# Optimization experiments

Hardware: AMD Instinct MI355X
Metric: run time of the kernel (lower is better)

Reference implementation:

```python
import math
import jax, jax.numpy as jnp
from jax import lax

D_MODEL = 2048
BATCH = 2
SEQ = 4096
DEPTH = 2

GRID_W = 64
CTX_LEN = 256
D_FF = 5504
N_MOD = 9
CHUNK = 128
A_WIDTH = 1024
A_GROUPS = 8
A_GROUP_DIM = A_WIDTH // A_GROUPS
B_WIDTH = 1024
B_HEAD_DIM = 64
B_HEADS = B_WIDTH // B_HEAD_DIM
DECAY_LORA = 96
ICL_LORA = 96
GATE_LORA = 256
C_HEADS = 8
C_HEAD_DIM = 64
C_WIDTH = C_HEADS * 2 * C_HEAD_DIM
BRANCH_W = 1024
N_BRANCH = 3
PROJ_SIZES = (A_WIDTH, A_WIDTH, 3 * B_WIDTH, GATE_LORA, 2 * DECAY_LORA, 2 * ICL_LORA, 3 * C_WIDTH, N_BRANCH * D_MODEL)
PROJ_W = sum(PROJ_SIZES)
ROPE_BASE = 10000.0
ROPE_AXIS_DIM = C_HEAD_DIM // 2
Q_BLOCK = 128
NORM_EPS = 1e-6
LN_X_EPS = 64e-5


def rms_norm(x, g, eps=NORM_EPS):
    x32 = x.astype(jnp.float32)
    y = x32 * lax.rsqrt(jnp.mean(x32 * x32, axis=-1, keepdims=True) + eps)
    return (y * g.astype(jnp.float32)).astype(x.dtype)


def modulate(h, shift, scale):
    return h * (1 + scale) + shift


def swiglu(h, w_in, w_out):
    gate, up = jnp.split(h @ w_in, 2, axis=-1)
    return (jax.nn.silu(gate) * up) @ w_out


def split_proj(p):
    out, start = [], 0
    for n in PROJ_SIZES:
        out.append(p[..., start:start + n])
        start += n
    return out


def conv3_centered(x, w):
    xp = jnp.pad(x, ((0, 0), (1, 1), (0, 0)))
    return xp[:, :-2] * w[0] + xp[:, 1:-1] * w[1] + xp[:, 2:] * w[2]


def rope_tables(n_tokens, dtype):
    rows = n_tokens // GRID_W
    row = jnp.repeat(jnp.arange(rows), GRID_W).astype(jnp.float32)
    col = jnp.tile(jnp.arange(GRID_W), rows).astype(jnp.float32)
    inv = 1.0 / (ROPE_BASE ** (jnp.arange(0, ROPE_AXIS_DIM, 2, dtype=jnp.float32) / ROPE_AXIS_DIM))
    ar, ac = row[:, None] * inv, col[:, None] * inv
    return tuple(t[:, None, None, :].astype(dtype) for t in (jnp.cos(ar), jnp.sin(ar), jnp.cos(ac), jnp.sin(ac)))


def _rotate(x, cos, sin):
    x1, x2 = jnp.split(x, 2, axis=-1)
    return jnp.concatenate([x1 * cos - x2 * sin, x2 * cos + x1 * sin], axis=-1)


def rope_2d(x, tabs):
    cr, sr, cc, sc = tabs
    return jnp.concatenate([_rotate(x[..., :ROPE_AXIS_DIM], cr, sr), _rotate(x[..., ROPE_AXIS_DIM:], cc, sc)], axis=-1)


def gmlp_branch(pu, pv, v_norm, ws, bs):
    bn, t, _ = pu.shape
    u = jax.nn.gelu(pu)
    v = rms_norm(jax.nn.gelu(pv).reshape(bn, t, A_GROUPS, A_GROUP_DIM), v_norm.reshape(A_GROUPS, A_GROUP_DIM))
    v = v.reshape(bn, t // CHUNK, CHUNK, A_GROUPS, A_GROUP_DIM)
    sv = jnp.einsum('gpq,bnqgc->bnpgc', ws, v) + bs.T[:, :, None]
    return u * sv.reshape(bn, t, A_WIDTH)


def rwkv_prep(p_rkv, p_w, p_a, conv_w, w0, w_up, a0, a_up, k_k, k_a):
    r, k, v = jnp.split(conv3_centered(p_rkv, conv_w), 3, axis=-1)
    bn, t, _ = r.shape
    f32 = jnp.float32
    heads = lambda z: z.astype(f32).reshape(z.shape[:-1] + (B_HEADS, B_HEAD_DIM))
    w_lo = w0 + jnp.einsum('btdr,drc->btdc', jnp.tanh(p_w.reshape(bn, t, 2, DECAY_LORA)), w_up)
    decay = jnp.exp(-jnp.exp(-jax.nn.softplus(-w_lo.astype(f32)) - 0.5))
    a = jax.nn.sigmoid((a0 + jnp.einsum('btdr,drc->btdc', p_a.reshape(bn, t, 2, ICL_LORA), a_up)).astype(f32))
    kk = heads(k * k_k)
    kk = kk * lax.rsqrt(jnp.sum(kk * kk, axis=-1, keepdims=True) + 1e-12)
    k_dir = k.astype(f32)[:, :, None, :] * (1 + (a - 1) * k_a.astype(f32))
    return (heads(r), heads(k_dir), heads(v), kk, heads(decay), heads(a))


def wkv7_scan(s0, decay, k, v, kk, a, r, reverse):
    seqs = (decay, k, v, kk, kk * a) + ((r,) if r is not None else ())
    xs = tuple(jnp.moveaxis(z, 1, 0) for z in seqs)

    def step(s, inp):
        w_t, k_t, v_t, kk_t, b_t = inp[:5]
        sa = jnp.einsum('bhvk,bhk->bhv', s, kk_t)
        s = s * w_t[:, :, None, :] - sa[..., None] * b_t[:, :, None, :] + v_t[..., None] * k_t[:, :, None, :]
        if r is None:
            return s, None
        return s, jnp.einsum('bhvk,bhk->bhv', s, inp[5])

    s, ys = lax.scan(step, s0, xs, reverse=reverse)
    return s, (None if r is None else jnp.moveaxis(ys, 0, 1))


def rwkv_bidirectional(prep_l, prep_c, ctx_out):
    r_l, kd_l, v_l, kk_l, dec_l, a_l = prep_l
    r_c, kd_c, v_c, kk_c, dec_c, a_c = prep_c
    s0 = jnp.zeros((r_l.shape[0], B_HEADS, B_HEAD_DIM, B_HEAD_DIM), jnp.float32)
    o_l, o_c = None, None
    for d in (0, 1):
        rev = d == 1
        s_c, yc_d = wkv7_scan(s0, dec_c[:, :, d], kd_c[:, :, d], v_c, kk_c, a_c[:, :, d], r_c if ctx_out else None, rev)
        _, yl_d = wkv7_scan(s_c, dec_l[:, :, d], kd_l[:, :, d], v_l, kk_l, a_l[:, :, d], r_l, rev)
        o_l = yl_d if o_l is None else o_l + yl_d
        if ctx_out:
            o_c = yc_d if o_c is None else o_c + yc_d
    return o_l, o_c


def rwkv_out(y, prep, p_g, g_up, ln_g, ln_b, r_k, out_dtype):
    r, k_dir, v = prep[0], prep[1], prep[2]
    mu = jnp.mean(y, axis=-1, keepdims=True)
    var = jnp.mean(jnp.square(y - mu), axis=-1, keepdims=True)
    y = (y - mu) * lax.rsqrt(var + LN_X_EPS) * ln_g.reshape(B_HEADS, B_HEAD_DIM) + ln_b.reshape(B_HEADS, B_HEAD_DIM)
    k_bar = 0.5 * (k_dir[:, :, 0] + k_dir[:, :, 1])
    y = y + jnp.sum(r * k_bar * r_k, axis=-1, keepdims=True) * v
    g = jax.nn.sigmoid(p_g) @ g_up
    bn, t = y.shape[:2]
    return y.reshape(bn, t, B_WIDTH).astype(out_dtype) * g


def diff_heads(p):
    q, k, v = jnp.split(p, 3, axis=-1)
    bn, t, _ = p.shape
    return (q.reshape(bn, t, C_HEADS, 2, C_HEAD_DIM), k.reshape(bn, t, C_HEADS, 2, C_HEAD_DIM),
            v.reshape(bn, t, C_HEADS, 2 * C_HEAD_DIM))


def diff_attn(q, k, v, lam):
    s = jnp.einsum('bqhjd,bkhjd->bhjqk', q, k).astype(jnp.float32) * (C_HEAD_DIM ** -0.5)
    p = jax.nn.softmax(s, axis=-1)
    attn = p[:, :, 0] - lam * p[:, :, 1]
    return jnp.einsum('bhqk,bkhe->bqhe', attn.astype(v.dtype), v)


def diff_post(o, subln, lam_init):
    return (rms_norm(o, subln) * (1.0 - lam_init)).reshape(o.shape[0], o.shape[1], C_WIDTH)


def gated_merge(ys, p_gate, b_gate, w_branch, w_out):
    gates = jnp.split(p_gate, N_BRANCH, axis=-1)
    z = jax.nn.sigmoid(gates[0] + b_gate[0]) * (ys[0] @ w_branch[0])
    for i in range(1, N_BRANCH):
        z = z + jax.nn.sigmoid(gates[i] + b_gate[i]) * (ys[i] @ w_branch[i])
    return z @ w_out


def token_mixer(h, hc, lp, lam_init, tabs, ctx_out):
    pl = split_proj(h @ lp['w_in'])
    pc = split_proj(hc @ lp['w_in'])
    ya = gmlp_branch(pl[0], pl[1], lp['gm_v_norm'], lp['gm_ws'], lp['gm_bs'])
    rw_args = (lp['rw_conv'], lp['rw_w0'], lp['rw_w_up'], lp['rw_a0'], lp['rw_a_up'], lp['rw_k_k'], lp['rw_k_a'])
    prep_l = rwkv_prep(pl[2], pl[4], pl[5], *rw_args)
    prep_c = rwkv_prep(pc[2], pc[4], pc[5], *rw_args)
    o_l, o_c = rwkv_bidirectional(prep_l, prep_c, ctx_out)
    out_args = (lp['rw_g_up'], lp['rw_ln_g'], lp['rw_ln_b'], lp['rw_r_k'])
    yb = rwkv_out(o_l, prep_l, pl[3], *out_args, h.dtype)
    lam_v = lp['da_lam'].astype(jnp.float32)
    lam = jnp.exp(jnp.sum(lam_v[0] * lam_v[1])) - jnp.exp(jnp.sum(lam_v[2] * lam_v[3])) + lam_init
    ql, kl, vl = diff_heads(pl[6])
    ql = rope_2d(rms_norm(ql, lp['da_q_norm']), tabs)
    kl = rope_2d(rms_norm(kl, lp['da_k_norm']), tabs)
    qc_raw, kc_raw, vc = diff_heads(pc[6])
    kc = rms_norm(kc_raw, lp['da_k_norm'])
    k_all = jnp.concatenate([kl, kc], axis=1)
    v_all = jnp.concatenate([vl, vc], axis=1)
    bn, t = h.shape[0], h.shape[1]
    nb = t // Q_BLOCK
    qb = jnp.moveaxis(ql.reshape(bn, nb, Q_BLOCK, C_HEADS, 2, C_HEAD_DIM), 1, 0)
    ob = lax.map(lambda qq: diff_attn(qq, k_all, v_all, lam), qb)
    o = jnp.moveaxis(ob, 0, 1).reshape(bn, t, C_HEADS, 2 * C_HEAD_DIM)
    yc = diff_post(o, lp['da_subln'], lam_init)
    y = gated_merge([ya, yb, yc], pl[7], lp['b_gate'], lp['w_branch'], lp['w_out'])
    if not ctx_out:
        return y, None
    ya_c = gmlp_branch(pc[0], pc[1], lp['gm_v_norm'], lp['gm_ws'], lp['gm_bs'])
    yb_c = rwkv_out(o_c, prep_c, pc[3], *out_args, hc.dtype)
    qc = rms_norm(qc_raw, lp['da_q_norm'])
    yc_c = diff_post(diff_attn(qc, kc, vc, lam), lp['da_subln'], lam_init)
    y_ctx = gated_merge([ya_c, yb_c, yc_c], pc[7], lp['b_gate'], lp['w_branch'], lp['w_out'])
    return y, y_ctx


def layer_forward(x, xc, mod, modc, lp, lam_init, tabs, last):
    ada = lambda m, j: m[..., j:j + 1, :]

    def half_ffn(z, m, i, w):
        hn = modulate(rms_norm(z, lp['norm_g'][i]), ada(m, 3 * i), ada(m, 3 * i + 1))
        return z + 0.5 * ada(m, 3 * i + 2) * swiglu(hn, lp['ffn_w_in'][w], lp['ffn_w_out'][w])

    x = half_ffn(x, mod, 0, 0)
    xc = half_ffn(xc, modc, 0, 0)
    h = modulate(rms_norm(x, lp['norm_g'][1]), ada(mod, 3), ada(mod, 4))
    hc = modulate(rms_norm(xc, lp['norm_g'][1]), ada(modc, 3), ada(modc, 4))
    y, yc = token_mixer(h, hc, lp, lam_init, tabs, ctx_out=not last)
    x = x + ada(mod, 5) * y
    x = half_ffn(x, mod, 2, 1)
    if not last:
        xc = xc + ada(modc, 5) * yc
        xc = half_ffn(xc, modc, 2, 1)
    return x, xc


def setup_inputs(seed: int = 0) -> dict:
    key = jax.random.key(seed)
    ks = jax.random.split(key, 32)
    nrm = lambda k, shape, s: jax.random.normal(k, shape, jnp.float32) * s
    L = DEPTH
    return {
        'x': nrm(ks[0], (BATCH, SEQ, D_MODEL), 1.0),
        'c': nrm(ks[1], (BATCH, D_MODEL), 1.0),
        'ctx': nrm(ks[2], (BATCH, CTX_LEN, D_MODEL), 1.0),
        'c_ctx': nrm(ks[3], (D_MODEL,), 1.0),
        'w_ada': nrm(ks[4], (L, D_MODEL, N_MOD * D_MODEL), 0.5 * D_MODEL ** -0.5),
        'b_ada': nrm(ks[5], (L, N_MOD * D_MODEL), 0.02),
        'norm_g': 1.0 + nrm(ks[6], (L, 3, D_MODEL), 0.02),
        'ffn_w_in': nrm(ks[7], (L, 2, D_MODEL, 2 * D_FF), D_MODEL ** -0.5),
        'ffn_w_out': nrm(ks[8], (L, 2, D_FF, D_MODEL), D_FF ** -0.5),
        'w_in': nrm(ks[9], (L, D_MODEL, PROJ_W), D_MODEL ** -0.5),
        'gm_v_norm': 1.0 + nrm(ks[10], (L, A_WIDTH), 0.02),
        'gm_ws': nrm(ks[11], (L, A_GROUPS, CHUNK, CHUNK), CHUNK ** -0.5),
        'gm_bs': 1.0 + nrm(ks[12], (L, A_GROUPS, CHUNK), 0.02),
        'rw_conv': nrm(ks[13], (L, 3, 3 * B_WIDTH), 0.3).at[:, 1].add(1.0),
        'rw_w0': nrm(ks[14], (L, 2, B_WIDTH), 0.5),
        'rw_w_up': nrm(ks[15], (L, 2, DECAY_LORA, B_WIDTH), DECAY_LORA ** -0.5),
        'rw_a0': nrm(ks[16], (L, 2, B_WIDTH), 0.5),
        'rw_a_up': nrm(ks[17], (L, 2, ICL_LORA, B_WIDTH), ICL_LORA ** -0.5),
        'rw_g_up': nrm(ks[18], (L, GATE_LORA, B_WIDTH), GATE_LORA ** -0.5),
        'rw_k_k': 1.0 + nrm(ks[19], (L, B_WIDTH), 0.1),
        'rw_k_a': 1.0 + nrm(ks[20], (L, B_WIDTH), 0.1),
        'rw_r_k': nrm(ks[21], (L, B_HEADS, B_HEAD_DIM), 0.1),
        'rw_ln_g': 1.0 + nrm(ks[22], (L, B_WIDTH), 0.02),
        'rw_ln_b': nrm(ks[23], (L, B_WIDTH), 0.02),
        'da_q_norm': 1.0 + nrm(ks[24], (L, C_HEAD_DIM), 0.02),
        'da_k_norm': 1.0 + nrm(ks[25], (L, C_HEAD_DIM), 0.02),
        'da_lam': nrm(ks[26], (L, 4, C_HEAD_DIM), 0.1),
        'da_subln': 1.0 + nrm(ks[27], (L, 2 * C_HEAD_DIM), 0.02),
        'w_branch': nrm(ks[28], (L, N_BRANCH, BRANCH_W, D_MODEL), BRANCH_W ** -0.5),
        'b_gate': nrm(ks[29], (L, N_BRANCH, D_MODEL), 0.02),
        'w_out': nrm(ks[30], (L, D_MODEL, D_MODEL), D_MODEL ** -0.5),
    }


def reference(x, c, ctx, c_ctx, w_ada, b_ada, norm_g, ffn_w_in, ffn_w_out, w_in, gm_v_norm, gm_ws, gm_bs,
              rw_conv, rw_w0, rw_w_up, rw_a0, rw_a_up, rw_g_up, rw_k_k, rw_k_a, rw_r_k, rw_ln_g, rw_ln_b,
              da_q_norm, da_k_norm, da_lam, da_subln, w_branch, b_gate, w_out):
    tabs = rope_tables(x.shape[1], x.dtype)
    xc = ctx
    for l in range(DEPTH):
        lp = dict(norm_g=norm_g[l], ffn_w_in=ffn_w_in[l], ffn_w_out=ffn_w_out[l], w_in=w_in[l],
                  gm_v_norm=gm_v_norm[l], gm_ws=gm_ws[l], gm_bs=gm_bs[l], rw_conv=rw_conv[l],
                  rw_w0=rw_w0[l], rw_w_up=rw_w_up[l], rw_a0=rw_a0[l], rw_a_up=rw_a_up[l], rw_g_up=rw_g_up[l],
                  rw_k_k=rw_k_k[l], rw_k_a=rw_k_a[l], rw_r_k=rw_r_k[l], rw_ln_g=rw_ln_g[l], rw_ln_b=rw_ln_b[l],
                  da_q_norm=da_q_norm[l], da_k_norm=da_k_norm[l], da_lam=da_lam[l], da_subln=da_subln[l],
                  w_branch=w_branch[l], b_gate=b_gate[l], w_out=w_out[l])
        mod = (jax.nn.silu(c) @ w_ada[l] + b_ada[l]).reshape(c.shape[0], N_MOD, D_MODEL)
        modc = (jax.nn.silu(c_ctx) @ w_ada[l] + b_ada[l]).reshape(N_MOD, D_MODEL)
        lam_init = 0.8 - 0.6 * math.exp(-0.3 * l)
        x, xc = layer_forward(x, xc, mod, modc, lp, lam_init, tabs, last=(l == DEPTH - 1))
    return x
```

## Files before the change

### kernel.hip

```cpp
#include <hip/hip_runtime.h>
#include <cstdio>
#include <cstdint>
namespace pg8 {
#define PG8_LAS __attribute__((address_space(3)))
typedef unsigned short bf16_t;
typedef short bf16x8 __attribute__((ext_vector_type(8)));
typedef float f32x4 __attribute__((ext_vector_type(4)));
typedef unsigned u32x4 __attribute__((ext_vector_type(4)));
constexpr int BM = 256, BK = 64, HALF = 128, HTB = HALF * BK * 2  , STAGE_BYTES = 8 * HTB, NXCD = 8, WGM = 8;

__host__ __device__ __forceinline__ int lds_byte(int r, int c) { const int st = (r >> 4) * 2 + (c >> 5), rr = r & 15, cc = c & 31, ob = rr * 64 + cc * 2; return st * 1024 + (ob ^ (((ob >> 9) & 1) << 5)); }
__host__ __device__ __forceinline__ void stage_rc(int b, int& R, int& C) { const int st = b / 1024, sb = b % 1024, swz = sb ^ (((sb >> 9) & 1) << 5); R = (st >> 1) * 16 + swz / 64; C = (st & 1) * 32 + (swz % 64) / 2; }
__host__ __device__ __forceinline__ int perm32(int rho) { const int n = rho >> 4, i = rho & 15; return 8 * (i >> 2) + 4 * n + (i & 3); }

struct Unit { int pm, pn, ks, kn, aux; };
struct Gemm { const bf16_t* A; const bf16_t* Bt; int M, N, K; };

struct StaticOrder {
    int nM, nN, nwg, G, c;
    __host__ __device__ void init(int M, int N, int G_, int c_) { nM = M / BM; nN = N / BM; nwg = nM * nN; G = G_; c = c_; }
    __host__ __device__ bool next(int i, Unit& u) const {
        const long L = (long)i * G + c; if (L >= nwg) return false;
        int wgid = (int)L; { const int q = nwg / NXCD, r = nwg % NXCD, xcd = wgid % NXCD, off = wgid / NXCD; wgid = (xcd < r ? xcd * (q + 1) : r * (q + 1) + (xcd - r) * q) + off; }
        const int nig = WGM * nN, gid = wgid / nig, fm = gid * WGM, gsz = (nM - fm) < WGM ? (nM - fm) : WGM;
        u.pm = fm + ((wgid % nig) % gsz); u.pn = (wgid % nig) / gsz; u.ks = 0; u.kn = 0; u.aux = 0; return true;
    }
    __device__ __forceinline__ void a_ready(const Unit&) const {}
    __device__ __forceinline__ void done(const Unit&) const {}
};

__device__ __forceinline__ unsigned cvt_pk_bf16(float lo, float hi) { unsigned r; asm volatile("v_cvt_pk_bf16_f32 %0, %1, %2" : "=v"(r) : "v"(lo), "v"(hi)); return r; }
typedef float f32x2 __attribute__((ext_vector_type(2)));
typedef unsigned u32x2 __attribute__((ext_vector_type(2)));
__device__ __forceinline__ float fsigmoid(float x) { return __builtin_amdgcn_rcpf(1.f + __expf(-x)); }
__device__ __forceinline__ float bflo(unsigned w) { return __builtin_bit_cast(float, w << 16); }
__device__ __forceinline__ float bfhi(unsigned w) { return __builtin_bit_cast(float, w & 0xffff0000u); }

struct EpiSwiglu {
    static constexpr bool PERM = true, AFTER_DRAIN = false;
    bf16_t* H; int ldh;
    __device__ __forceinline__ void operator()(const f32x4 (&acc)[2][2][4][2], const Unit& u, int wr, int wc, int fr, int fq) const {
        const int col0 = u.pn * HALF + wc * 32 + 8 * fq, row0 = u.pm * BM + wr * 64 + fr;
#pragma unroll
        for (int ai = 0; ai < 2; ++ai)
#pragma unroll
            for (int m = 0; m < 4; ++m) {
                const f32x4 g0 = acc[ai][0][m][0], g1 = acc[ai][0][m][1], u0 = acc[ai][1][m][0], u1 = acc[ai][1][m][1];
                float o[8];
#pragma unroll
                for (int e = 0; e < 4; ++e) { o[e] = g0[e] * fsigmoid(g0[e]) * u0[e]; o[4 + e] = g1[e] * fsigmoid(g1[e]) * u1[e]; }
                u32x4 w; w.x = cvt_pk_bf16(o[0], o[1]); w.y = cvt_pk_bf16(o[2], o[3]); w.z = cvt_pk_bf16(o[4], o[5]); w.w = cvt_pk_bf16(o[6], o[7]);
                *(u32x4*)(H + (size_t)(row0 + ai * HALF + m * 16) * ldh + col0) = w;
            }
    }
};

struct EpiResid {
    static constexpr bool PERM = true, AFTER_DRAIN = false;
    const float* xin; long din; float* out; long dout; const float* gvec; int gstride; float scale; int nlat_tiles, tiles_per_set; float* part; int nctx_rows;
    __device__ __forceinline__ void operator()(const f32x4 (&acc)[2][2][4][2], const Unit& u, int wr, int wc, int fr, int fq) const {
        const bool isctx = u.pm >= nlat_tiles;
        const int set = isctx ? 2 : (u.pm / tiles_per_set);
        const float* gv = gvec + (size_t)set * gstride;
        const int colb = u.pn * BM + wc * 32 + 8 * fq;
        const long rbase = (long)(u.pm * BM + wr * 64 + fr) * 2048 + colb;
        const float* xi = xin + rbase + (isctx ? din : 0L); float* xo = out + rbase + (isctx ? dout : 0L);
        f32x4 gg[2][2];
#pragma unroll
        for (int bj = 0; bj < 2; ++bj)
#pragma unroll
            for (int n = 0; n < 2; ++n) gg[bj][n] = *(const f32x4*)(gv + colb + bj * HALF + 4 * n) * scale;
        if (u.kn != 0) {
            float* pp = part + ((size_t)u.aux * (size_t)nctx_rows + (size_t)((u.pm - nlat_tiles) * BM + wr * 64 + fr)) * 2048 + colb;
#pragma unroll
            for (int ai = 0; ai < 2; ++ai)
#pragma unroll
                for (int m = 0; m < 4; ++m)
#pragma unroll
                    for (int bj = 0; bj < 2; ++bj)
#pragma unroll
                        for (int n = 0; n < 2; ++n) *(f32x4*)(pp + (size_t)(ai * HALF + m * 16) * 2048 + bj * HALF + 4 * n) = gg[bj][n] * acc[ai][bj][m][n];
            return;
        }
#pragma unroll
        for (int ai = 0; ai < 2; ++ai) {
            f32x4 xv[4][2][2];
#pragma unroll
            for (int m = 0; m < 4; ++m)
#pragma unroll
                for (int bj = 0; bj < 2; ++bj)
#pragma unroll
                    for (int n = 0; n < 2; ++n) xv[m][bj][n] = *(const f32x4*)(xi + (size_t)(ai * HALF + m * 16) * 2048 + bj * HALF + 4 * n);
#pragma unroll
            for (int m = 0; m < 4; ++m)
#pragma unroll
                for (int bj = 0; bj < 2; ++bj)
#pragma unroll
                    for (int n = 0; n < 2; ++n) *(f32x4*)(xo + (size_t)(ai * HALF + m * 16) * 2048 + bj * HALF + 4 * n) = xv[m][bj][n] + gg[bj][n] * acc[ai][bj][m][n];
        }
    }
};
struct SplitCtxOrder {
    int G, c, nlat_tiles, nctx_tiles, nsplit, ntk;
    __device__ __forceinline__ bool next(int i, Unit& u) const {
        const int e = i * G + c, nl = nlat_tiles * 8;
        if (e < nl) { u.pm = e >> 3; u.pn = e & 7; u.ks = 0; u.kn = 0; u.aux = 0; return true; }
        const int f = e - nl; if (f >= nctx_tiles * 8 * nsplit) return false;
        const int sp = f % nsplit, t = f / nsplit, np = ntk >> 1, p0 = sp * np / nsplit, p1 = (sp + 1) * np / nsplit;
        u.pm = nlat_tiles + (t >> 3); u.pn = t & 7; u.ks = 2 * p0; u.kn = 2 * (p1 - p0); u.aux = sp; return true;
    }
    __device__ __forceinline__ void a_ready(const Unit&) const {}
    __device__ __forceinline__ void done(const Unit&) const {}
};
struct LoraOrder : StaticOrder {
    __device__ __forceinline__ bool next(int i, Unit& u) const {
        if (!StaticOrder::next(i, u)) return false;
        const int sec = u.pn >> 2; int k4 = 4; asm volatile("" : "+s"(k4));
        u.ks = sec == 0 ? 0 : (sec <= 2 ? 4 : 8); u.kn = k4; return true;
    }
};

__device__ __forceinline__ float ftanh_e(float x) { return 1.f - 2.f * __builtin_amdgcn_rcpf(__expf(2.f * x) + 1.f); }
__device__ __forceinline__ float gelu_e(float x) { return 0.5f * x * (1.f + ftanh_e(0.7978845608f * (x + 0.044715f * x * x * x))); }
struct EpiProj {
    static constexpr bool PERM = true, AFTER_DRAIN = false;
    bf16_t* P; int ldp; bf16_t* ACT; bf16_t* QK; const float* qn; const float* kn; const float* rope; int nlat_rows, tseq;
    __device__ __forceinline__ void operator()(const f32x4 (&acc)[2][2][4][2], const Unit& u, int wr, int wc, int fr, int fq) const {
        const int pn = u.pn, row0 = u.pm * BM + wr * 64 + fr;
        if (pn >= 23 && pn <= 30) {
            const bool isq = pn <= 26; const int gi = (pn - 23) * 4 + wc;
            const float* gain = isq ? qn : kn;
            f32x4 gg[2][2];
#pragma unroll
            for (int bj = 0; bj < 2; ++bj)
#pragma unroll
                for (int n = 0; n < 2; ++n) gg[bj][n] = *(const f32x4*)(gain + bj * 32 + n * 16 + 4 * fq);
            const float qs = isq ? 0.18033688011112042f : 1.f;
#pragma unroll
            for (int ai = 0; ai < 2; ++ai)
#pragma unroll
                for (int m = 0; m < 4; ++m) {
                    const int row = row0 + ai * HALF + m * 16;
                    f32x4 x[2][2]; float ss = 0.f;
#pragma unroll
                    for (int bj = 0; bj < 2; ++bj)
#pragma unroll
                        for (int n = 0; n < 2; ++n) { x[bj][n] = acc[ai][bj][m][n]; ss += (x[bj][n][0] * x[bj][n][0] + x[bj][n][1] * x[bj][n][1]) + (x[bj][n][2] * x[bj][n][2] + x[bj][n][3] * x[bj][n][3]); }
                    ss += __shfl_xor(ss, 16); ss += __shfl_xor(ss, 32);
                    const float rinv = __builtin_amdgcn_rsqf(ss * (1.f / 64.f) + 1e-6f);
#pragma unroll
                    for (int bj = 0; bj < 2; ++bj)
#pragma unroll
                        for (int n = 0; n < 2; ++n) x[bj][n] = x[bj][n] * rinv * gg[bj][n];
                    if (row < nlat_rows) { const int t = row & (tseq - 1);
#pragma unroll
                        for (int bj = 0; bj < 2; ++bj) { const int p = bj == 0 ? (t >> 6) : (t & 63);
                            const f32x4 cs0 = *(const f32x4*)(rope + (p * 16 + 4 * fq) * 2), cs1 = *(const f32x4*)(rope + (p * 16 + 4 * fq) * 2 + 4);
                            const f32x4 c = {cs0[0], cs0[2], cs1[0], cs1[2]}, s = {cs0[1], cs0[3], cs1[1], cs1[3]};
                            const f32x4 a = x[bj][0], b2 = x[bj][1];
                            x[bj][0] = a * c - b2 * s; x[bj][1] = b2 * c + a * s; } }
                    bf16_t* dst = QK + (size_t)row * 2048 + gi * 64 + 8 * fq;
#pragma unroll
                    for (int bj = 0; bj < 2; ++bj) { const f32x4 v0 = x[bj][0] * qs, v1 = x[bj][1] * qs;
                        u32x4 w; w.x = cvt_pk_bf16(v0[0], v0[1]); w.y = cvt_pk_bf16(v0[2], v0[3]); w.z = cvt_pk_bf16(v1[0], v1[1]); w.w = cvt_pk_bf16(v1[2], v1[3]);
                        *(u32x4*)(dst + bj * 32) = w; }
                }
            return;
        }
        if (pn >= 20 && pn <= 22) {
#pragma unroll
            for (int bj = 0; bj < 2; ++bj) {
                const int cc = bj * HALF + wc * 32 + 8 * fq;
                int dcol, fn;
                if (pn == 20) { dcol = cc; fn = 1; }
                else if (pn == 21) { if (cc < 96) { dcol = 256 + cc; fn = 2; } else if (cc < 192) { dcol = 384 + (cc - 96); fn = 2; } else { dcol = 512 + (cc - 192); fn = 0; } }
                else { if (cc < 32) { dcol = 576 + cc; fn = 0; } else if (cc < 128) { dcol = 640 + (cc - 32); fn = 0; } else { dcol = -1; fn = 0; } }
                if (dcol < 0) continue;
#pragma unroll
                for (int ai = 0; ai < 2; ++ai)
#pragma unroll
                    for (int m = 0; m < 4; ++m) {
                        f32x4 v0 = acc[ai][bj][m][0], v1 = acc[ai][bj][m][1];
                        if (fn != 0) {
#pragma unroll
                            for (int e = 0; e < 4; ++e) { v0[e] = fn == 1 ? fsigmoid(v0[e]) : ftanh_e(v0[e]); v1[e] = fn == 1 ? fsigmoid(v1[e]) : ftanh_e(v1[e]); } }
                        u32x4 w; w.x = cvt_pk_bf16(v0[0], v0[1]); w.y = cvt_pk_bf16(v0[2], v0[3]); w.z = cvt_pk_bf16(v1[0], v1[1]); w.w = cvt_pk_bf16(v1[2], v1[3]);
                        *(u32x4*)(ACT + (size_t)(row0 + ai * HALF + m * 16) * 768 + dcol) = w;
                    }
            }
            return;
        }
        const bool dogelu = pn < 8;
        const int col0 = pn * BM + wc * 32 + 8 * fq;
#pragma unroll
        for (int ai = 0; ai < 2; ++ai)
#pragma unroll
            for (int m = 0; m < 4; ++m) {
                bf16_t* rowp = P + (size_t)(row0 + ai * HALF + m * 16) * ldp + col0;
#pragma unroll
                for (int bj = 0; bj < 2; ++bj) {
                    f32x4 v0 = acc[ai][bj][m][0], v1 = acc[ai][bj][m][1];
                    if (dogelu) {
#pragma unroll
                        for (int e = 0; e < 4; ++e) { v0[e] = gelu_e(v0[e]); v1[e] = gelu_e(v1[e]); } }
                    u32x4 w; w.x = cvt_pk_bf16(v0[0], v0[1]); w.y = cvt_pk_bf16(v0[2], v0[3]); w.z = cvt_pk_bf16(v1[0], v1[1]); w.w = cvt_pk_bf16(v1[2], v1[3]);
                    *(u32x4*)(rowp + bj * HALF) = w;
                }
            }
    }
};

struct EpiLora {
    static constexpr bool PERM = true, AFTER_DRAIN = false;
    float* LO; const float* w0; const float* a0;
    __device__ __forceinline__ void operator()(const f32x4 (&acc)[2][2][4][2], const Unit& u, int wr, int wc, int fr, int fq) const {
        const int sec = u.pn >> 2;
        const int col0 = u.pn * BM + wc * 32 + 8 * fq, row0 = u.pm * BM + wr * 64 + fr, c0 = col0 - sec * 1024;
        const float* bp = (sec <= 2 ? w0 + (sec <= 1 ? 0 : 1024) : a0 + (sec - 3) * 1024) + c0;
#pragma unroll
        for (int ai = 0; ai < 2; ++ai)
#pragma unroll
            for (int m = 0; m < 4; ++m) {
                float* rowp = LO + (size_t)(row0 + ai * HALF + m * 16) * 5120 + col0;
#pragma unroll
                for (int bj = 0; bj < 2; ++bj)
#pragma unroll
                    for (int n = 0; n < 2; ++n) {
                        f32x4 v = acc[ai][bj][m][n];
                        if (sec >= 1) { v = v + *(const f32x4*)(bp + bj * HALF + 4 * n);
#pragma unroll
                            for (int e = 0; e < 4; ++e) { const float s = fsigmoid(v[e]); v[e] = (sec <= 2) ? __expf(-0.60653066f * s) : s; }
                        }
                        *(f32x4*)(rowp + bj * HALF + 4 * n) = v;
                    }
                asm volatile("" ::: "memory");
            }
    }
};

struct EpiMerge {
    static constexpr bool PERM = true, AFTER_DRAIN = false;
    const bf16_t* pgate; int ldp;
    const float* bgate;
    float* ZF; bf16_t* Z; int mtiles;
    __device__ __forceinline__ void operator()(const f32x4 (&acc)[2][2][4][2], const Unit& u, int wr, int wc, int fr, int fq) const {
        const int br = u.pn >> 3, pn = u.pn & 7, pm = u.pm - mtiles * br;
        const int col0 = pn * BM + wc * 32 + 8 * fq, row0 = pm * BM + wr * 64 + fr;
        f32x4 bb[2][2];
#pragma unroll
        for (int bj = 0; bj < 2; ++bj)
#pragma unroll
            for (int n = 0; n < 2; ++n) bb[bj][n] = *(const f32x4*)(bgate + br * 2048 + col0 + bj * HALF + 4 * n);
#pragma unroll
        for (int ai = 0; ai < 2; ++ai)
#pragma unroll
            for (int mp = 0; mp < 2; ++mp) {
                u32x4 pg[2][2]; f32x4 zf[2][2][2];
#pragma unroll
                for (int mm = 0; mm < 2; ++mm)
#pragma unroll
                    for (int bj = 0; bj < 2; ++bj) { const size_t row = (size_t)(row0 + ai * HALF + (2 * mp + mm) * 16);
                        pg[mm][bj] = *(const u32x4*)(pgate + row * ldp + br * 2048 + col0 + bj * HALF);
                        if (br >= 1) { zf[mm][bj][0] = *(const f32x4*)(ZF + row * 2048 + col0 + bj * HALF); zf[mm][bj][1] = *(const f32x4*)(ZF + row * 2048 + col0 + bj * HALF + 4); } }
#pragma unroll
                for (int mm = 0; mm < 2; ++mm)
#pragma unroll
                    for (int bj = 0; bj < 2; ++bj) { const int m = 2 * mp + mm; const size_t row = (size_t)(row0 + ai * HALF + m * 16); const u32x4 q = pg[mm][bj];
                        f32x4 g0, g1;
                        g0[0] = bflo(q.x); g0[1] = bfhi(q.x); g0[2] = bflo(q.y); g0[3] = bfhi(q.y); g1[0] = bflo(q.z); g1[1] = bfhi(q.z); g1[2] = bflo(q.w); g1[3] = bfhi(q.w);
                        g0 = g0 + bb[bj][0]; g1 = g1 + bb[bj][1];
                        f32x4 v0, v1;
#pragma unroll
                        for (int e = 0; e < 4; ++e) { v0[e] = fsigmoid(g0[e]) * acc[ai][bj][m][0][e]; v1[e] = fsigmoid(g1[e]) * acc[ai][bj][m][1][e]; }
                        float* zp = ZF + row * 2048 + col0 + bj * HALF;
                        if (br >= 1) { v0 = v0 + zf[mm][bj][0]; v1 = v1 + zf[mm][bj][1]; }
                        if (br <= 1) { *(f32x4*)zp = v0; *(f32x4*)(zp + 4) = v1; }
                        else { u32x4 w; w.x = cvt_pk_bf16(v0[0], v0[1]); w.y = cvt_pk_bf16(v0[2], v0[3]); w.z = cvt_pk_bf16(v1[0], v1[1]); w.w = cvt_pk_bf16(v1[2], v1[3]);
                            *(u32x4*)(Z + row * 2048 + col0 + bj * HALF) = w; } }
            }
    }
};
struct MergeOrder {
    int G, c, mtiles, mactive;
    __device__ __forceinline__ bool next(int i, Unit& u) const {
        const int t = (i / 3) * G + c, br = i % 3; if (t >= mactive * 8) return false;
        u.pm = (t >> 3) + mtiles * br; u.pn = (t & 7) + 8 * br; u.ks = 0; u.kn = 0; u.aux = 0; return true;
    }
    __device__ __forceinline__ void a_ready(const Unit&) const {}
    __device__ __forceinline__ void done(const Unit&) const {}
};

template <class Epi, class Sched, bool ALIGN_EPI = false, bool SP2 = false>
__device__ __forceinline__ void gemm_phase(PG8_LAS unsigned char* lds, const Gemm g, const Sched& S, const Epi& E) {
    const int tid = threadIdx.x, wid = __builtin_amdgcn_readfirstlane(tid >> 6), lane = tid & 63, wr = wid >> 2, wc = wid & 3, fr = lane & 15, fq = lane >> 4;
    const int K = g.K, nt = K / BK;
    unsigned voffA[2], voffB[2];
#pragma unroll
    for (int i = 0; i < 2; ++i) { int R, C; stage_rc(tid * 16 + i * 8192, R, C); const int Rb = Epi::PERM ? ((R & ~31) + perm32(R & 31)) : R;
        voffA[i] = (unsigned)(R * K + C) * 2u; voffB[i] = (unsigned)(Rb * K + C) * 2u; }
    const size_t kstep = (size_t)(BK * 2);
    const size_t hstep = (size_t)HALF * K * 2;
    const size_t tstep = 2 * hstep;
    const unsigned ldsw = (unsigned)wid * 1024u;
    const int aoff = lds_byte(wr * 64 + fr, fq * 8), boff = lds_byte(wc * 32 + fr, fq * 8);
#define PG8_SA(b, h) (((b) * 2 + (h)) * HTB)
#define PG8_SB(b, h) ((4 + (b) * 2 + (h)) * HTB)
#define PG8_STAGE(bufoff, gbase, voff) do { _Pragma("unroll") for (int _i = 0; _i < 2; ++_i) \
        __builtin_amdgcn_global_load_lds((const unsigned*)((const char*)(gbase) + (voff)[_i]), (PG8_LAS unsigned*)(lds + (bufoff) + ldsw + _i * 8192), 16, 0, 0); } while (0)
#define PG8_LDA(dst, b, h) do { _Pragma("unroll") for (int m = 0; m < 4; ++m) _Pragma("unroll") for (int k = 0; k < 2; ++k) dst[m][k] = *(const PG8_LAS bf16x8*)(lds + PG8_SA(b, h) + aoff + m * 2048 + k * 1024); } while (0)
#define PG8_LDB(dst, b, h) do { _Pragma("unroll") for (int n = 0; n < 2; ++n) _Pragma("unroll") for (int k = 0; k < 2; ++k) dst[n][k] = *(const PG8_LAS bf16x8*)(lds + PG8_SB(b, h) + boff + n * 2048 + k * 1024); } while (0)
#define PG8_MMA(ai, bj, At, Bt) do { __builtin_amdgcn_s_setprio(1); _Pragma("unroll") for (int m = 0; m < 4; ++m) _Pragma("unroll") for (int n = 0; n < 2; ++n) _Pragma("unroll") for (int k = 0; k < 2; ++k) \
        acc[ai][bj][m][n] = __builtin_amdgcn_mfma_f32_16x16x32_bf16(Bt[n][k], At[m][k], acc[ai][bj][m][n], 0, 0, 0); __builtin_amdgcn_s_setprio(0); } while (0)
#define PG8_WAIT_V(n) asm volatile("s_waitcnt vmcnt(" #n ")" ::: "memory")
#define PG8_WAIT_L(n) asm volatile("s_waitcnt lgkmcnt(" #n ")" ::: "memory")
#define PG8_BAR __builtin_amdgcn_s_barrier()
#define PG8_SCHED __builtin_amdgcn_sched_barrier(0)
    Unit cur, nxt; int ui = 0;
    if (!S.next(0, cur)) return;
    f32x4 acc[2][2][4][2];
#pragma unroll
    for (int a = 0; a < 2; ++a)
#pragma unroll
        for (int b = 0; b < 2; ++b)
#pragma unroll
            for (int m = 0; m < 4; ++m)
#pragma unroll
                for (int n = 0; n < 2; ++n) acc[a][b][m][n] = (f32x4){0.f, 0.f, 0.f, 0.f};
    bf16x8 At[4][2], B0[2][2], B1[2][2];
    const char* cA = (const char*)g.A + (size_t)cur.pm * tstep + (size_t)cur.ks * kstep; const char* cB = (const char*)g.Bt + (size_t)cur.pn * tstep + (size_t)cur.ks * kstep;
    int ntc = cur.kn ? cur.kn : nt;
    S.a_ready(cur);
    if constexpr (SP2) {
        PG8_STAGE(PG8_SB(0, 0), cB, voffB); PG8_STAGE(PG8_SB(0, 1), cB + hstep, voffB); PG8_STAGE(PG8_SA(0, 0), cA, voffA); PG8_STAGE(PG8_SA(0, 1), cA + hstep, voffA);
        if (wr == 1) PG8_BAR;
        PG8_WAIT_V(2); PG8_BAR;
        PG8_STAGE(PG8_SB(1, 0), cB + kstep, voffB); PG8_STAGE(PG8_SA(1, 0), cA + kstep, voffA); PG8_STAGE(PG8_SB(1, 1), cB + hstep + kstep, voffB);
        PG8_WAIT_V(6); PG8_BAR;
    } else {
        PG8_STAGE(PG8_SB(0, 0), cB, voffB); PG8_STAGE(PG8_SA(0, 0), cA, voffA); PG8_STAGE(PG8_SB(0, 1), cB + hstep, voffB); PG8_STAGE(PG8_SA(0, 1), cA + hstep, voffA);
        if (wr == 1) PG8_BAR;
        PG8_WAIT_V(4); PG8_BAR;
        PG8_STAGE(PG8_SB(1, 0), cB + kstep, voffB); PG8_STAGE(PG8_SA(1, 0), cA + kstep, voffA); PG8_STAGE(PG8_SB(1, 1), cB + hstep + kstep, voffB);
        PG8_WAIT_V(6); PG8_BAR;
    }
    for (;;) {
        const bool has_next = S.next(ui + 1, nxt);
        const char* nA = has_next ? (const char*)g.A + (size_t)nxt.pm * tstep + (size_t)nxt.ks * kstep : cA; const char* nB = has_next ? (const char*)g.Bt + (size_t)nxt.pn * tstep + (size_t)nxt.ks * kstep : cB;
        for (int t = 0; t < ntc; t += 2) {
            const bool last = (t == ntc - 2);
            const char* a1 = cA + (size_t)(t + 1) * kstep;
            const char* a2 = last ? nA : cA + (size_t)(t + 2) * kstep; const char* b2 = last ? nB : cB + (size_t)(t + 2) * kstep;
            const char* a3 = a2 + kstep; const char* b3 = b2 + kstep;
            if (last && has_next) S.a_ready(nxt);
            if constexpr (SP2) {
            PG8_LDB(B0, 0, 0); PG8_LDB(B1, 0, 1); PG8_SCHED; PG8_LDA(At, 0, 0); PG8_STAGE(PG8_SA(1, 1), a1 + hstep, voffA);
            PG8_WAIT_V(8); PG8_WAIT_L(0); PG8_BAR; PG8_MMA(0, 0, At, B0); PG8_MMA(0, 1, At, B1); PG8_BAR; PG8_SCHED;
            PG8_LDA(At, 0, 1); PG8_STAGE(PG8_SB(0, 0), b2, voffB); PG8_STAGE(PG8_SB(0, 1), b2 + hstep, voffB); PG8_STAGE(PG8_SA(0, 0), a2, voffA);
            PG8_WAIT_V(8); PG8_WAIT_L(0); PG8_BAR; PG8_MMA(1, 0, At, B0); PG8_MMA(1, 1, At, B1); PG8_BAR; PG8_SCHED;
            PG8_LDB(B0, 1, 0); PG8_LDB(B1, 1, 1); PG8_SCHED; PG8_LDA(At, 1, 0); PG8_STAGE(PG8_SA(0, 1), a2 + hstep, voffA);
            PG8_WAIT_V(8); PG8_WAIT_L(0); PG8_BAR; PG8_MMA(0, 0, At, B0); PG8_MMA(0, 1, At, B1); PG8_BAR; PG8_SCHED;
            PG8_LDA(At, 1, 1); PG8_STAGE(PG8_SB(1, 0), b3, voffB); PG8_STAGE(PG8_SB(1, 1), b3 + hstep, voffB); PG8_STAGE(PG8_SA(1, 0), a3, voffA);
            PG8_WAIT_V(8); PG8_WAIT_L(0); PG8_BAR; PG8_MMA(1, 0, At, B0); PG8_MMA(1, 1, At, B1); PG8_BAR; PG8_SCHED;
            } else {
            PG8_LDB(B0, 0, 0); PG8_SCHED; PG8_LDA(At, 0, 0); PG8_STAGE(PG8_SA(1, 1), a1 + hstep, voffA);
            PG8_WAIT_L(8); PG8_BAR; PG8_WAIT_L(0); PG8_MMA(0, 0, At, B0); PG8_BAR; PG8_SCHED;
            PG8_LDB(B1, 0, 1); PG8_STAGE(PG8_SB(0, 0), b2, voffB);
            PG8_BAR; PG8_WAIT_L(0); PG8_MMA(0, 1, At, B1); PG8_BAR;
            PG8_LDA(At, 0, 1); PG8_STAGE(PG8_SA(0, 0), a2, voffA);
            PG8_BAR; PG8_WAIT_L(0); PG8_MMA(1, 0, At, B0); PG8_BAR; PG8_SCHED;
            PG8_STAGE(PG8_SB(0, 1), b2 + hstep, voffB);
            PG8_WAIT_V(6); PG8_BAR; PG8_MMA(1, 1, At, B1); PG8_BAR;
            PG8_LDB(B0, 1, 0); PG8_SCHED; PG8_LDA(At, 1, 0); PG8_STAGE(PG8_SA(0, 1), a2 + hstep, voffA);
            PG8_WAIT_L(8); PG8_BAR; PG8_WAIT_L(0); PG8_MMA(0, 0, At, B0); PG8_BAR; PG8_SCHED;
            PG8_LDB(B1, 1, 1); PG8_STAGE(PG8_SB(1, 0), b3, voffB);
            PG8_BAR; PG8_WAIT_L(0); PG8_MMA(0, 1, At, B1); PG8_BAR;
            PG8_LDA(At, 1, 1); PG8_STAGE(PG8_SA(1, 0), a3, voffA);
            PG8_BAR; PG8_WAIT_L(0); PG8_MMA(1, 0, At, B0); PG8_BAR; PG8_SCHED;
            PG8_STAGE(PG8_SB(1, 1), b3 + hstep, voffB);
            PG8_WAIT_V(6); PG8_BAR; PG8_MMA(1, 1, At, B1); PG8_BAR;
            }
        }
        if constexpr (ALIGN_EPI) { if (wr == 0) PG8_BAR; }
        if constexpr (!Epi::AFTER_DRAIN) { E(acc, cur, wr, wc, fr, fq); S.done(cur); }
        if (!has_next) break;
#pragma unroll
        for (int a = 0; a < 2; ++a)
#pragma unroll
            for (int b = 0; b < 2; ++b)
#pragma unroll
                for (int m = 0; m < 4; ++m)
#pragma unroll
                    for (int n = 0; n < 2; ++n) acc[a][b][m][n] = (f32x4){0.f, 0.f, 0.f, 0.f};
        cur = nxt; cA = nA; cB = nB; ++ui; ntc = cur.kn ? cur.kn : nt;
        if constexpr (ALIGN_EPI) { if (wr == 1) PG8_BAR; }
    }
    PG8_WAIT_V(0);
    if constexpr (!ALIGN_EPI) { if (wr == 0) PG8_BAR; }
    PG8_BAR;
    if constexpr (Epi::AFTER_DRAIN) { E.fused(acc, cur, wr, wc, fr, fq, lds, wid, lane); S.done(cur); }
#undef PG8_SA
#undef PG8_SB
#undef PG8_STAGE
#undef PG8_LDA
#undef PG8_LDB
#undef PG8_MMA
#undef PG8_WAIT_V
#undef PG8_WAIT_L
#undef PG8_BAR
#undef PG8_SCHED
}
}

constexpr int NWAVES = 8, NTHR = NWAVES * 64;
constexpr int DM = 2048, FF = 5504, FF2 = 2 * FF, NLAT = 8192, NCTX = 512, MT = NLAT + NCTX, TSEQ = 4096, TCTX = 256;
constexpr int PROJ = 14976, PROJP = 15104;
constexpr int P_U = 0, P_V = 1024, P_RKV = 2048, P_G = 5120, P_W = 5376, P_A = 5568, P_QKV = 5760, P_GATE = 8832;
constexpr int P_V2 = 31 * 256, P_GATE2 = 35 * 256;
constexpr int ACTW = 768, LOW = 5120;
constexpr int NLAYER = 2, NMOD = 9;

constexpr size_t MiB = 1u << 20;
constexpr size_t al(size_t x) { return (x + MiB - 1) / MiB * MiB; }
constexpr size_t WS_CTL = 0, CTL_ZERO_BYTES = 1 * MiB;
constexpr size_t WS_MODS = 1 * MiB;
constexpr size_t WS_ROPE = WS_MODS + al((size_t)NLAYER * 3 * NMOD * DM * 4);
constexpr size_t WS_WF1 = WS_ROPE + MiB;
constexpr size_t SZ_WF1 = (size_t)FF2 * DM * 2;
constexpr size_t WS_WF2 = WS_WF1 + al(4 * SZ_WF1);
constexpr size_t SZ_WF2 = (size_t)DM * FF * 2;
constexpr size_t WS_WIN = WS_WF2 + al(4 * SZ_WF2);
constexpr size_t SZ_WIN = (size_t)PROJP * DM * 2;
constexpr size_t WS_WLO = WS_WIN + al(2 * SZ_WIN);
constexpr size_t SZ_WLO = (size_t)LOW * ACTW * 2;
constexpr size_t WS_WBR = WS_WLO + al(2 * SZ_WLO);
constexpr size_t SZ_WBR = (size_t)3 * DM * 1024 * 2;
constexpr size_t WS_WOUT = WS_WBR + al(2 * SZ_WBR);
constexpr size_t SZ_WOUT = (size_t)DM * DM * 2;
constexpr size_t WS_XS = WS_WOUT + al(2 * SZ_WOUT);
constexpr size_t WS_XN = WS_XS + al((size_t)MT * DM * 4);
constexpr size_t WS_P = WS_XN + al((size_t)MT * DM * 2);
constexpr size_t WS_R1 = WS_P + al((size_t)MT * PROJP * 2);
constexpr size_t WS_ACT = WS_R1 + al((size_t)MT * LOW * 4);
constexpr size_t WS_RKVK = WS_ACT + al((size_t)MT * ACTW * 2);
constexpr size_t WS_QK = WS_RKVK + al((size_t)MT * 4096 * 2);
constexpr size_t WS_YS = WS_QK + al((size_t)MT * DM * 2);
constexpr size_t WS_Y3 = WS_YS + al((size_t)2 * MT * 1024 * 4);
constexpr size_t WS_OJ = WS_Y3 + al((size_t)3 * MT * 1024 * 2);
constexpr size_t WS_PART = WS_OJ + al((size_t)2 * MT * 1024 * 4);
constexpr size_t WS_END = WS_PART + al((size_t)16 * NCTX * DM * 4);

constexpr int CW_TMO = 0, CW_CODE = 1, CW_BAR = 4096;

constexpr int RING_BYTES = 131072, LDSCTL_OFF = RING_BYTES, MISC_OFF = LDSCTL_OFF + 320, LDS_BYTES = 147456;

#define GAS __attribute__((address_space(1)))
#define LAS __attribute__((address_space(3)))
typedef unsigned short bf16;
typedef unsigned v4u __attribute__((ext_vector_type(4)));
typedef unsigned v2u __attribute__((ext_vector_type(2)));
typedef float f32x4 __attribute__((ext_vector_type(4)));
typedef short bf16x8 __attribute__((ext_vector_type(8)));
typedef GAS unsigned gu32;
#define RLX_AGENT __ATOMIC_RELAXED, __HIP_MEMORY_SCOPE_AGENT
__device__ __forceinline__ unsigned f2bf(float f) { unsigned u = __builtin_bit_cast(unsigned, f); return (u + 0x7fffu + ((u >> 16) & 1u)) >> 16; }
__device__ __forceinline__ unsigned pk2(float lo, float hi) { return f2bf(lo) | (f2bf(hi) << 16); }
__device__ __forceinline__ float bflo(unsigned w) { return __builtin_bit_cast(float, w << 16); }
__device__ __forceinline__ float bfhi(unsigned w) { return __builtin_bit_cast(float, w & 0xffff0000u); }
__device__ __forceinline__ float bf1(bf16 h) { return __builtin_bit_cast(float, (unsigned)h << 16); }
__device__ __forceinline__ void unpack8(const v4u w, float (&f)[8]) { f[0] = bflo(w.x); f[1] = bfhi(w.x); f[2] = bflo(w.y); f[3] = bfhi(w.y); f[4] = bflo(w.z); f[5] = bfhi(w.z); f[6] = bflo(w.w); f[7] = bfhi(w.w); }
__device__ __forceinline__ v4u pack8(const float (&f)[8]) { v4u w; w.x = pk2(f[0], f[1]); w.y = pk2(f[2], f[3]); w.z = pk2(f[4], f[5]); w.w = pk2(f[6], f[7]); return w; }
__device__ __forceinline__ float fsigm(float x) { return __builtin_amdgcn_rcpf(1.f + __expf(-x)); }
__device__ __forceinline__ float ftanh(float x) { return 1.f - 2.f * __builtin_amdgcn_rcpf(__expf(2.f * x) + 1.f); }
__device__ __forceinline__ float gelu_t(float x) { return 0.5f * x * (1.f + ftanh(0.7978845608f * (x + 0.044715f * x * x * x))); }
__device__ __forceinline__ float wave_sum(float v) {
#pragma unroll
    for (int o = 1; o < 64; o <<= 1) v += __shfl_xor(v, o);
    return v;
}
#define XB_TMO      128
#define XB_XCNT(j)  (256  + 64 * (j))
#define XB_XSUB(j)  (1280 + 64 * (j))
#define XB_XGEN(j)  (2304 + 64 * (j))
#define XB_TOP      3328
#define XB_TOPGEN   3392
#define XCD_BAR_WORDS 3456
#define XB_SPIN_CAP (1u << 18)

__device__ __forceinline__ unsigned xb_ld(unsigned* p)              { return __hip_atomic_load(p, __ATOMIC_RELAXED, __HIP_MEMORY_SCOPE_AGENT); }
__device__ __forceinline__ unsigned xb_add(unsigned* p, unsigned v) { return __hip_atomic_fetch_add(p, v, __ATOMIC_RELAXED, __HIP_MEMORY_SCOPE_AGENT); }
__device__ __forceinline__ unsigned xb_xcc_id() { return (unsigned)__builtin_amdgcn_s_getreg((3 << 11) | 20) & 0xFu; }
#define XB_SPIN(cond, bar) do { unsigned _sp = 0; while (cond) { __builtin_amdgcn_s_sleep(1); \
    if ((++_sp & 255u) == 0u) { if (xb_ld(&(bar)[XB_TMO])) break; if (_sp > XB_SPIN_CAP) { atomicAdd(&(bar)[XB_TMO], 1u); break; } } } } while (0)

struct XcdBarrier {
    unsigned* bar; unsigned x;
    volatile LAS unsigned* st;
};

__device__ __forceinline__ XcdBarrier xcd_barrier_post(unsigned* bar, volatile LAS unsigned* st) {
    XcdBarrier b; b.bar = bar; b.x = xb_xcc_id(); b.st = st;
    if (threadIdx.x == 0) (void)xb_add(&bar[XB_XCNT(b.x)], 1u);
    return b;
}
__device__ __forceinline__ void xcd_barrier_complete(unsigned* bar, unsigned x, unsigned& nloc, unsigned& nx) {
    const unsigned G = gridDim.x * gridDim.y * gridDim.z;
    unsigned sum, cnt, mine, sp = 0u;
    for (;;) {
        sum = 0u; cnt = 0u; mine = 0u;
#pragma unroll
        for (unsigned j = 0; j < 16; ++j) { const unsigned c = xb_ld(&bar[XB_XCNT(j)]); sum += c; cnt += (c > 0u) ? 1u : 0u; mine = (j == x) ? c : mine; }
        if (sum == G) break;
        __builtin_amdgcn_s_sleep(1);
        if ((++sp & 255u) == 0u) { if (xb_ld(&bar[XB_TMO])) break; if (sp > XB_SPIN_CAP) { atomicAdd(&bar[XB_TMO], 1u); break; } }
    }
    nloc = mine > 0u ? mine : 1u; nx = cnt > 0u ? cnt : 1u;
}

__device__ __forceinline__ void xcd_barrier(const XcdBarrier& b) {
    asm volatile("s_waitcnt vmcnt(0)" ::: "memory");
    __syncthreads();
    if (threadIdx.x == 0) {
        unsigned* bar = b.bar;
        __builtin_amdgcn_s_waitcnt(0);
        unsigned nloc = b.st[0], nx = b.st[1];
        if (nloc == 0u) { xcd_barrier_complete(bar, b.x, nloc, nx); b.st[0] = nloc; b.st[1] = nx; }
        const unsigned old = xb_add(&bar[XB_XSUB(b.x)], 1u);
        const unsigned gen = old / nloc;
        if (old + 1u == (gen + 1u) * nloc) {
            __builtin_amdgcn_fence(__ATOMIC_RELEASE, "agent");
            asm volatile("s_waitcnt vmcnt(0)" ::: "memory");
            const unsigned og = xb_add(&bar[XB_TOP], 1u);
            const unsigned tg = og / nx;
            if (og + 1u == (tg + 1u) * nx) xb_add(&bar[XB_TOPGEN], 1u);
            else XB_SPIN(xb_ld(&bar[XB_TOPGEN]) == tg, bar);
            __builtin_amdgcn_fence(__ATOMIC_ACQUIRE, "agent");
            xb_add(&bar[XB_XGEN(b.x)], 1u);
            asm volatile("s_waitcnt vmcnt(0)" ::: "memory");
        } else {
            XB_SPIN(xb_ld(&bar[XB_XGEN(b.x)]) == gen, bar);
            __builtin_amdgcn_fence(__ATOMIC_ACQUIRE, "agent");
            asm volatile("s_waitcnt vmcnt(0)" ::: "memory");
        }
    }
    __syncthreads();
}

struct Args { const float* in[31]; float* out; unsigned char* ws; int ph_lo, ph_hi; };
enum In { I_X = 0, I_C, I_CTX, I_CCTX, I_WADA, I_BADA, I_NORMG, I_FFNIN, I_FFNOUT, I_WIN, I_GMVN, I_GMWS, I_GMBS, I_CONV, I_W0, I_WUP, I_A0, I_AUP, I_GUP, I_KK, I_KA, I_RK, I_LNG, I_LNB,
          I_QN, I_KN, I_LAM, I_SUBLN, I_WBR, I_BGATE, I_WOUT };

__device__ __forceinline__ void ph_ada(const Args& a, int l, LAS unsigned char* lds, int tid, int vcu, int G) {
    LAS float* sc = (LAS float*)lds;
    LAS float* red = sc + 3 * 2048;
    const float* c = a.in[I_C]; const float* cc = a.in[I_CCTX];
    for (int i = tid; i < 3 * 2048; i += NTHR) { const float x = i < 4096 ? c[i] : cc[i - 4096]; sc[i] = x * fsigm(x); }
    __syncthreads();
    const int lane = tid & 63, wave = tid >> 6;
    float* mods = (float*)(a.ws + WS_MODS);
    for (int u = vcu; u < 288; u += G) {
        const int jc = u, j = jc * 64 + lane;
        const float* W = a.in[I_WADA] + (size_t)l * 2048 * 18432 + j;
        float s0 = 0.f, s1 = 0.f, s2 = 0.f;
        const int k0 = wave * 256;
#pragma unroll 8
        for (int k = 0; k < 256; ++k) { const float w = W[(size_t)(k0 + k) * 18432]; s0 += sc[k0 + k] * w; s1 += sc[2048 + k0 + k] * w; s2 += sc[4096 + k0 + k] * w; }
        red[(wave * 3 + 0) * 64 + lane] = s0; red[(wave * 3 + 1) * 64 + lane] = s1; red[(wave * 3 + 2) * 64 + lane] = s2;
        __syncthreads();
        if (wave < 3) { float s = a.in[I_BADA][(size_t)l * 18432 + j];
#pragma unroll
            for (int w8 = 0; w8 < 8; ++w8) s += red[(w8 * 3 + wave) * 64 + lane];
            mods[(size_t)(l * 3 + wave) * 18432 + j] = s; }
        __syncthreads();
    }
}
__device__ __forceinline__ void transpose_item(const float* W, int N, int sc0, bf16* WT, int Kd, int nd0, int k0, LAS float* scr, int lane, bool permq = false) {
    if (sc0 >= 0) {
#pragma unroll 8
        for (int i = 0; i < 32; ++i) { const int kk = 2 * i + (lane >> 5); scr[kk * 33 + (lane & 31)] = W[(size_t)(k0 + kk) * N + sc0 + (lane & 31)]; }
    } else {
#pragma unroll 8
        for (int i = 0; i < 32; ++i) { const int kk = 2 * i + (lane >> 5); scr[kk * 33 + (lane & 31)] = 0.f; }
    }
    asm volatile("s_waitcnt lgkmcnt(0)" ::: "memory");
    const int c = lane & 7;
#pragma unroll
    for (int j = 0; j < 4; ++j) { const int n = (lane >> 3) + 8 * j;
        const int ns = permq ? (((n & 7) < 4) ? 4 * (n >> 3) + (n & 7) : 16 + 4 * (n >> 3) + (n & 7) - 4) : n;
        const LAS float* s = scr + (8 * c) * 33 + ns;
        v4u o; o.x = pk2(s[0 * 33], s[1 * 33]); o.y = pk2(s[2 * 33], s[3 * 33]); o.z = pk2(s[4 * 33], s[5 * 33]); o.w = pk2(s[6 * 33], s[7 * 33]);
        *(GAS v4u*)(WT + (size_t)(nd0 + n) * Kd + k0 + 8 * c) = o; }
    asm volatile("s_waitcnt lgkmcnt(0)" ::: "memory");
}
__device__ __forceinline__ void ph_weights(const Args& a, int l, LAS unsigned char* lds, int tid, int vcu, int G) {
    const int lane = tid & 63, wave = tid >> 6;
    LAS float* scr = (LAS float*)(lds + wave * 16384);
    const int gw = vcu * NWAVES + wave, NGW = G * NWAVES;
    constexpr int I_F1 = 32 * (FF2 / 32), I_F2 = (FF / 64) * (DM / 32), I_IN = 32 * (PROJP / 32), I_BR = 16 * (DM / 32), I_WO = 32 * (DM / 32);
    constexpr int NITEMS = 2 * I_F1 + 2 * I_F2 + I_IN + 3 * I_BR + I_WO;
    unsigned char* ws = a.ws;
    for (int it = gw; it < NITEMS; it += NGW) {
        int r = it;
        if (r < 2 * I_F1) { const int mi = l * 2 + r / I_F1, q = r % I_F1, nb = q % (FF2 / 32), kb = q / (FF2 / 32), nd0 = 32 * nb, pn = nd0 >> 8, rr = nd0 & 255;
            const int sc0 = rr < 128 ? pn * 128 + rr : FF + pn * 128 + (rr - 128);
            transpose_item(a.in[I_FFNIN] + (size_t)mi * DM * FF2, FF2, sc0, (bf16*)(ws + WS_WF1 + (size_t)mi * SZ_WF1), DM, nd0, 64 * kb, scr, lane); continue; }
        r -= 2 * I_F1;
        if (r < 2 * I_F2) { const int mi = l * 2 + r / I_F2, q = r % I_F2, nb = q % (DM / 32), kb = q / (DM / 32);
            transpose_item(a.in[I_FFNOUT] + (size_t)mi * FF * DM, DM, 32 * nb, (bf16*)(ws + WS_WF2 + (size_t)mi * SZ_WF2), FF, 32 * nb, 64 * kb, scr, lane); continue; }
        r -= 2 * I_F2;
        if (r < I_IN) { const int mi = l, q = r, nb = q % (PROJP / 32), kb = q / (PROJP / 32), nd0 = 32 * nb, T = nd0 >> 8, cc = nd0 & 255;
            int sc0; bool pq = false;
            if (T <= 21) sc0 = nd0;
            else if (T == 22) sc0 = cc < 128 ? nd0 : -1;
            else if (T <= 30) { sc0 = P_QKV + ((T - 23) * 4 + ((cc >> 5) & 3)) * 64 + (cc >> 7) * 32; pq = true; }
            else if (T <= 34) sc0 = P_QKV + 2048 + (nd0 - 31 * 256);
            else sc0 = P_GATE + (nd0 - 35 * 256);
            transpose_item(a.in[I_WIN] + (size_t)mi * DM * PROJ, PROJ, sc0, (bf16*)(ws + WS_WIN + (size_t)mi * SZ_WIN), DM, nd0, 64 * kb, scr, lane, pq); continue; }
        r -= I_IN;
        if (r < 3 * I_BR) { const int mi = l * 3 + r / I_BR, q = r % I_BR, nb = q % (DM / 32), kb = q / (DM / 32);
            transpose_item(a.in[I_WBR] + (size_t)mi * 1024 * DM, DM, 32 * nb, (bf16*)(ws + WS_WBR + (size_t)mi * ((size_t)DM * 1024 * 2)), 1024, 32 * nb, 64 * kb, scr, lane); continue; }
        r -= 3 * I_BR;
        { const int mi = l, q = r, nb = q % (DM / 32), kb = q / (DM / 32);
            transpose_item(a.in[I_WOUT] + (size_t)mi * DM * DM, DM, 32 * nb, (bf16*)(ws + WS_WOUT + (size_t)mi * SZ_WOUT), DM, 32 * nb, 64 * kb, scr, lane); }
    }
}
__device__ __forceinline__ void ph_small(const Args& a, int tid, int vcu, int G) {
    unsigned char* ws = a.ws;
    const int gt = vcu * NTHR + tid, NGT = G * NTHR;
    for (int i = gt; i < NLAYER * LOW * (ACTW / 8); i += NGT) {
        const int l = i / (LOW * (ACTW / 8)), q = i % (LOW * (ACTW / 8)), n = q / (ACTW / 8), k0 = (q % (ACTW / 8)) * 8, sec = n >> 10, cc = n & 1023;
        float f[8];
#pragma unroll
        for (int e = 0; e < 8; ++e) { const int k = k0 + e; float v = 0.f;
            if (sec == 0) { if (k < 256) v = a.in[I_GUP][((size_t)l * 256 + k) * 1024 + cc]; }
            else if (sec <= 2) { const int d = sec - 1, kb = 256 + 128 * d; if (k >= kb && k < kb + 96) v = a.in[I_WUP][((size_t)(l * 2 + d) * 96 + (k - kb)) * 1024 + cc]; }
            else { const int d = sec - 3, kb = 512 + 128 * d; if (k >= kb && k < kb + 96) v = a.in[I_AUP][((size_t)(l * 2 + d) * 96 + (k - kb)) * 1024 + cc]; }
            f[e] = v; }
        *(GAS v4u*)((bf16*)(ws + WS_WLO) + ((size_t)l * LOW + n) * ACTW + k0) = pack8(f);
    }
    for (int i = gt; i < 64 * 16; i += NGT) { const int p = i >> 4, ii = i & 15;
        const float inv = exp2f(-(float)(2 * ii) * (1.f / 32.f) * 13.287712379549449f);
        const float rev = (float)p * inv * 0.15915494309189535f;
        float* rt = (float*)(ws + WS_ROPE) + 2 * i; rt[0] = __builtin_amdgcn_cosf(rev); rt[1] = __builtin_amdgcn_sinf(rev); }
}

__device__ __forceinline__ void norm_row_store(f32x4 (&v)[8], int m, const float* gain, const float* mods, int si, bf16* XN, int lane) {
    float ss = 0.f;
#pragma unroll
    for (int j = 0; j < 8; ++j) ss += (v[j].x * v[j].x + v[j].y * v[j].y) + (v[j].z * v[j].z + v[j].w * v[j].w);
    const float rinv = 1.f / sqrtf(wave_sum(ss) * (1.f / DM) + 1e-6f);
    const int set = m < TSEQ ? 0 : (m < NLAT ? 1 : 2);
    const float* sh = mods + (size_t)(set * NMOD + si) * DM; const float* scl = sh + DM;
#pragma unroll
    for (int j = 0; j < 8; ++j) { const int col = 4 * lane + 256 * j;
        const f32x4 g = *(const GAS f32x4*)(gain + col), s1 = *(const GAS f32x4*)(scl + col), s0 = *(const GAS f32x4*)(sh + col);
        const f32x4 o = (v[j] * rinv * g) * (s1 + 1.f) + s0;
        v2u w; w.x = pk2(o.x, o.y); w.y = pk2(o.z, o.w);
        *(GAS v2u*)(XN + (size_t)m * DM + col) = w; }
}
__device__ __forceinline__ void ph_norm(const float* xl, const float* xc, const float* gain, const float* mods  , int si, bf16* XN, float* xs_out, const float* part, int nsplit, int nrows, int gw, int NGW, int lane) {
    for (int m = gw; m < NLAT; m += 2 * NGW) {
        const int m2 = m + NGW; const bool two = m2 < NLAT;
        f32x4 v[8], u[8];
#pragma unroll
        for (int j = 0; j < 8; ++j) v[j] = *(const GAS f32x4*)(xl + (size_t)m * DM + 4 * lane + 256 * j);
        if (two) {
#pragma unroll
            for (int j = 0; j < 8; ++j) u[j] = *(const GAS f32x4*)(xl + (size_t)m2 * DM + 4 * lane + 256 * j); }
        norm_row_store(v, m, gain, mods, si, XN, lane);
        if (two) norm_row_store(u, m2, gain, mods, si, XN, lane);
    }
    if (nrows > NLAT && (gw & 3) == 0) for (int r = gw >> 2; r < NCTX; r += NGW >> 2) {
        const int m = NLAT + r;
        f32x4 v[8];
#pragma unroll
        for (int j = 0; j < 8; ++j) v[j] = *(const GAS f32x4*)(xc + (size_t)r * DM + 4 * lane + 256 * j);
        if (part != nullptr)
#pragma nounroll
        for (int s = 0; s < nsplit; s += 2) {
            f32x4 p[2][8];
#pragma unroll
            for (int q = 0; q < 2; ++q)
#pragma unroll
                for (int j = 0; j < 8; ++j) p[q][j] = *(const GAS f32x4*)(part + ((size_t)(s + q) * NCTX + r) * DM + 4 * lane + 256 * j);
#pragma unroll
            for (int q = 0; q < 2; ++q)
#pragma unroll
                for (int j = 0; j < 8; ++j) v[j] = v[j] + p[q][j]; }
#pragma unroll
        for (int j = 0; j < 8; ++j) *(GAS f32x4*)(xs_out + (size_t)m * DM + 4 * lane + 256 * j) = v[j];
        norm_row_store(v, m, gain, mods, si, XN, lane);
    }
}

struct RkvkItem { v4u x[3][3]; int m, c0; bool hp, hn; };
__device__ __forceinline__ void rkvk_load(RkvkItem& it, const bf16* P, int i) {
    const int m = i >> 7, c0 = (i & 127) * 8; it.m = m; it.c0 = c0;
    const int t = m < NLAT ? (m & (TSEQ - 1)) : ((m - NLAT) & (TCTX - 1)), tl = m < NLAT ? TSEQ : TCTX;
    it.hp = t > 0; it.hn = t < tl - 1;
#pragma unroll
    for (int sec = 0; sec < 3; ++sec) { const bf16* pc = P + (size_t)m * PROJP + P_RKV + sec * 1024 + c0;
        it.x[sec][1] = *(const GAS v4u*)pc;
        it.x[sec][0] = it.hp ? *(const GAS v4u*)(pc - PROJP) : (v4u){0u, 0u, 0u, 0u};
        it.x[sec][2] = it.hn ? *(const GAS v4u*)(pc + PROJP) : (v4u){0u, 0u, 0u, 0u}; }
}
__device__ __forceinline__ void rkvk_finish(const RkvkItem& it, bf16* RK, const float* cw, const float* kkw) {
    const int c0 = it.c0; float rkv[3][8];
#pragma unroll
    for (int sec = 0; sec < 3; ++sec) { const int col = sec * 1024 + c0; float x0[8], x1[8], x2[8];
        unpack8(it.x[sec][0], x0); unpack8(it.x[sec][1], x1); unpack8(it.x[sec][2], x2);
#pragma unroll
        for (int e = 0; e < 8; ++e) rkv[sec][e] = x1[e] * cw[3072 + col + e] + x0[e] * cw[col + e] + x2[e] * cw[2 * 3072 + col + e]; }
    float kk8[8]; float ss = 0.f;
#pragma unroll
    for (int e = 0; e < 8; ++e) { kk8[e] = rkv[1][e] * kkw[c0 + e]; ss += kk8[e] * kk8[e]; }
    ss += __shfl_xor(ss, 1); ss += __shfl_xor(ss, 2); ss += __shfl_xor(ss, 4);
    const float rinv = 1.f / sqrtf(ss + 1e-12f);
    GAS v4u* dst = (GAS v4u*)(RK + (size_t)it.m * 4096 + c0 * 4);
#pragma unroll
    for (int j = 0; j < 4; ++j) { v4u o; o.x = pk2(rkv[0][2 * j], rkv[1][2 * j]); o.y = pk2(rkv[2][2 * j], kk8[2 * j] * rinv); o.z = pk2(rkv[0][2 * j + 1], rkv[1][2 * j + 1]); o.w = pk2(rkv[2][2 * j + 1], kk8[2 * j + 1] * rinv); dst[j] = o; }
}
__device__ __forceinline__ void ph_e1(const Args& a, int l, int gt, int NGT) {
    const bf16* P = (const bf16*)(a.ws + WS_P); bf16* RK = (bf16*)(a.ws + WS_RKVK);
    const float* cw = a.in[I_CONV] + (size_t)l * 3 * 3072; const float* kkw = a.in[I_KK] + l * 1024;
    constexpr int NI = MT * 128;
    for (int i = gt; i < NI; i += 2 * NGT) {
        RkvkItem A, B; const bool two = i + NGT < NI;
        rkvk_load(A, P, i); if (two) rkvk_load(B, P, i + NGT);
        rkvk_finish(A, RK, cw, kkw); if (two) rkvk_finish(B, RK, cw, kkw);
    }
}

__device__ __forceinline__ void ph_gmlp(const Args& a, int l, LAS unsigned char* lds, int tid, int vcu, int G) {
    constexpr int VP = 136;
    LAS bf16* vnT = (LAS bf16*)lds;
    const bf16* P = (const bf16*)(a.ws + WS_P); bf16* YA = (bf16*)(a.ws + WS_Y3);
    const float* vng = a.in[I_GMVN] + l * 1024; const float* wsm = a.in[I_GMWS] + (size_t)l * 8 * 128 * 128; const float* bs = a.in[I_GMBS] + l * 8 * 128;
    const int lane = tid & 63, w = tid >> 6, fr = lane & 15, fq = lane >> 4;
    for (int u = vcu; u < (MT / 128) * 8; u += G) {
        const int n = u >> 3, g = u & 7, m0 = n * 128;
        { const int q = tid >> 2, qt = tid & 3; const bf16* src = P + (size_t)(m0 + q) * PROJP + P_V + g * 128 + qt * 32;
            float v[32]; float ss = 0.f;
#pragma unroll
            for (int j = 0; j < 4; ++j) { float f[8]; unpack8(*(const GAS v4u*)(src + 8 * j), f);
#pragma unroll
                for (int e = 0; e < 8; ++e) { const float x = f[e]; v[8 * j + e] = x; ss += x * x; } }
            ss += __shfl_xor(ss, 1); ss += __shfl_xor(ss, 2);
            const float rinv = 1.f / sqrtf(ss * (1.f / 128.f) + 1e-6f);
#pragma unroll
            for (int e = 0; e < 32; ++e) { const int c = qt * 32 + e; vnT[c * VP + q] = (bf16)f2bf(v[e] * rinv * vng[g * 128 + c]); } }
        __syncthreads();
        pg8::f32x4 acc[8];
#pragma unroll
        for (int cb = 0; cb < 8; ++cb) acc[cb] = (pg8::f32x4){0.f, 0.f, 0.f, 0.f};
#pragma unroll
        for (int ks = 0; ks < 4; ++ks) {
            const float* wr = wsm + ((size_t)g * 128 + 16 * w + fr) * 128 + ks * 32 + 8 * fq;
            const f32x4 w0 = *(const GAS f32x4*)wr, w1 = *(const GAS f32x4*)(wr + 4);
            v4u aw; aw.x = pk2(w0.x, w0.y); aw.y = pk2(w0.z, w0.w); aw.z = pk2(w1.x, w1.y); aw.w = pk2(w1.z, w1.w);
            const bf16x8 af = __builtin_bit_cast(bf16x8, aw);
#pragma unroll
            for (int cb = 0; cb < 8; ++cb) { const bf16x8 bfr = *(const LAS bf16x8*)(vnT + (cb * 16 + fr) * VP + ks * 32 + 8 * fq);
                acc[cb] = __builtin_amdgcn_mfma_f32_16x16x32_bf16(af, bfr, acc[cb], 0, 0, 0); }
        }
#pragma unroll
        for (int cb = 0; cb < 8; ++cb)
#pragma unroll
            for (int i = 0; i < 4; ++i) { const int p = 16 * w + 4 * fq + i, c = cb * 16 + fr;
                const float pu = bf1(P[(size_t)(m0 + p) * PROJP + P_U + g * 128 + c]);
                YA[(size_t)(m0 + p) * 1024 + g * 128 + c] = (bf16)f2bf(pu * (acc[cb][i] + bs[g * 128 + p])); }
        __syncthreads();
    }
}

namespace att {
using bf16x8 = __attribute__((ext_vector_type(8))) short;
using s16x4  = __attribute__((ext_vector_type(4))) short;
using f32x16 = __attribute__((ext_vector_type(16))) float;
using u32x4  = __attribute__((ext_vector_type(4))) unsigned;
constexpr int NW = 8, QBLK = 32, KVBLK = 64;
constexpr float THRL = 11.5f;
constexpr int SHM_V = KVBLK * 128 * 2, SHM_K = KVBLK * 64 * 2, SHM_ATTN = 2 * SHM_V + 2 * SHM_K + NW * 64 * 4;
#define KSWZ(row, colB) ((row) * 128 + ((colB) ^ ((((row) >> 1) & 7) << 4)))
#define SBAR() __builtin_amdgcn_sched_barrier(0)
__device__ __forceinline__ int crow(int r, int hi) { return (r & 3) + 8 * (r >> 2) + 4 * hi; }
__device__ __forceinline__ unsigned cvtpk(float lo, float hi) { unsigned r; asm volatile("v_cvt_pk_bf16_f32 %0, %1, %2" : "=v"(r) : "v"(lo), "v"(hi)); return r; }
__device__ __forceinline__ void partialSM(f32x16& p0, f32x16& p1, float& m_reg, float& mn, float& alpha) {
  float pmax = p0[0];
#pragma unroll
  for (int r = 1; r < 16; ++r) pmax = fmaxf(pmax, p0[r]);
#pragma unroll
  for (int r = 0; r < 16; ++r) pmax = fmaxf(pmax, p1[r]);
  { auto rr = __builtin_amdgcn_permlane32_swap(__float_as_uint(pmax), __float_as_uint(pmax), false, false);
    pmax = fmaxf(__uint_as_float(rr[0]), __uint_as_float(rr[1])); }
  if (__builtin_expect(__all(pmax - m_reg <= THRL), 1)) { mn = m_reg; alpha = 1.f; }
  else { mn = fmaxf(m_reg, pmax); alpha = __builtin_amdgcn_exp2f(m_reg - mn); m_reg = mn; }
#pragma unroll
  for (int r = 0; r < 16; ++r) p0[r] = p0[r] - mn;
#pragma unroll
  for (int r = 0; r < 16; ++r) p1[r] = p1[r] - mn;
#pragma unroll
  for (int r = 0; r < 16; ++r) p0[r] = __builtin_amdgcn_exp2f(p0[r]);
}
__device__ __forceinline__ void finishSM(f32x16& p0, f32x16& p1, float alpha, float& l_reg, bf16x8& pa0, bf16x8& pa1, bf16x8& pa2, bf16x8& pa3) {
#pragma unroll
  for (int r = 0; r < 16; ++r) p1[r] = __builtin_amdgcn_exp2f(p1[r]);
  float ps = 0;
#pragma unroll
  for (int r = 0; r < 16; ++r) ps += p0[r];
#pragma unroll
  for (int r = 0; r < 16; ++r) ps += p1[r];
  { auto rr = __builtin_amdgcn_permlane32_swap(__float_as_uint(ps), __float_as_uint(ps), false, false);
    ps = __uint_as_float(rr[0]) + __uint_as_float(rr[1]); }
  l_reg = l_reg * alpha + ps;
#define PK4(P, BASE, OUT) do { unsigned a0 = cvtpk(P[BASE + 0], P[BASE + 1]), a1 = cvtpk(P[BASE + 2], P[BASE + 3]);   \
    unsigned b0 = cvtpk(P[BASE + 4], P[BASE + 5]), b1 = cvtpk(P[BASE + 6], P[BASE + 7]);                              \
    auto r0 = __builtin_amdgcn_permlane32_swap(a0, b0, false, false); auto r1 = __builtin_amdgcn_permlane32_swap(a1, b1, false, false); \
    u32x4 w = {r0[0], r1[0], r0[1], r1[1]}; OUT = *reinterpret_cast<bf16x8*>(&w); } while (0)
  PK4(p0, 0, pa0); PK4(p0, 8, pa1); PK4(p1, 0, pa2); PK4(p1, 8, pa3);
#undef PK4
}
__device__ __forceinline__ void qkt(f32x16& p0, f32x16& p1, const unsigned short* Ks, const bf16x8* qr, int r32, int hi) {
  p0 = f32x16{}; p1 = f32x16{};
#pragma unroll
  for (int d0 = 0; d0 < 4; ++d0) { int cb = (d0 * 16 + hi * 8) * 2;
    bf16x8 b0 = *reinterpret_cast<const bf16x8*>((const char*)Ks + KSWZ(r32, cb));
    bf16x8 b1 = *reinterpret_cast<const bf16x8*>((const char*)Ks + KSWZ(32 + r32, cb));
    p0 = __builtin_amdgcn_mfma_f32_32x32x16_bf16(b0, qr[d0], p0, 0, 0, 0);
    p1 = __builtin_amdgcn_mfma_f32_32x32x16_bf16(b1, qr[d0], p1, 0, 0, 0); }
}
__device__ __forceinline__ int v_st(int k, int c) { const int kk = (k & ~0xC) | ((k & 4) << 1) | ((k & 8) >> 1); return ((kk >> 3) * 4 + (c >> 5)) * 512 + ((kk & 7) * 32 + (c & 31)) * 2; }
__device__ __forceinline__ int v_rd_base(int lane) { return ((lane & 3) << 3) | (((lane >> 2) & 3) << 6) | (((lane >> 4) & 1) << 5) | (((lane >> 5) & 1) << 8); }
constexpr int v_rd_off(int d0, int ks, int half) { return d0 * 512 + ks * 4096 + half * 2048; }
template <int OFF> __device__ __forceinline__ s16x4 tr_read(int vb) {
  s16x4 r; asm volatile("ds_read_b64_tr_b16 %0, %1 offset:%2" : "=&v"(r) : "v"(vb), "i"(OFF) : "memory"); return r;
}
template <int D0> __device__ __forceinline__ void pv_one(f32x16& od, int vb, bf16x8 pa0, bf16x8 pa1, bf16x8 pa2, bf16x8 pa3) {
  const s16x4 l0 = tr_read<v_rd_off(D0, 0, 0)>(vb), h0 = tr_read<v_rd_off(D0, 0, 1)>(vb), l1 = tr_read<v_rd_off(D0, 1, 0)>(vb), h1 = tr_read<v_rd_off(D0, 1, 1)>(vb);
  const s16x4 l2 = tr_read<v_rd_off(D0, 2, 0)>(vb), h2 = tr_read<v_rd_off(D0, 2, 1)>(vb), l3 = tr_read<v_rd_off(D0, 3, 0)>(vb), h3 = tr_read<v_rd_off(D0, 3, 1)>(vb);
  asm volatile("s_waitcnt lgkmcnt(0)" ::: "memory"); SBAR();
#define PK(L, H) (bf16x8){L[0], L[1], L[2], L[3], H[0], H[1], H[2], H[3]}
  od = __builtin_amdgcn_mfma_f32_32x32x16_bf16(pa0, PK(l0, h0), od, 0, 0, 0);
  od = __builtin_amdgcn_mfma_f32_32x32x16_bf16(pa1, PK(l1, h1), od, 0, 0, 0);
  od = __builtin_amdgcn_mfma_f32_32x32x16_bf16(pa2, PK(l2, h2), od, 0, 0, 0);
  od = __builtin_amdgcn_mfma_f32_32x32x16_bf16(pa3, PK(l3, h3), od, 0, 0, 0);
#undef PK
}
__device__ __forceinline__ void pv_d0(f32x16* o, int vb, bf16x8 pa0, bf16x8 pa1, bf16x8 pa2, bf16x8 pa3) {
  pv_one<0>(o[0], vb, pa0, pa1, pa2, pa3); pv_one<1>(o[1], vb, pa0, pa1, pa2, pa3); pv_one<2>(o[2], vb, pa0, pa1, pa2, pa3); pv_one<3>(o[3], vb, pa0, pa1, pa2, pa3);
}
__device__ __forceinline__ void attn_unit(const unsigned short* __restrict__ Qb, const unsigned short* __restrict__ Kb, const unsigned short* __restrict__ Vb,
                                          float* __restrict__ Ob, int NT, int ntl, int klat, int kctx, char* lds) {
  constexpr int LDQ = 2048, LDKK = 2048, LDV = 15104, LDO = 1024;
  const int tid = threadIdx.x, wid = tid >> 6, lane = tid & 63, r32 = lane & 31, hi = lane >> 5;
  unsigned short* V_lds = (unsigned short*)lds; unsigned short* K_lds = (unsigned short*)(lds + 2 * SHM_V);
  float* ws = (float*)(lds + 2 * SHM_V + 2 * SHM_K) + wid * 64; float* li_l = ws; float* al_l = ws + 32;
  float m_reg = -1e30f, l_reg = 0; f32x16 o[4] = {}; bf16x8 qr[4];
  const unsigned short* Qw = Qb + (long)(wid * QBLK + r32) * LDQ + hi * 8;
#pragma unroll
  for (int d0 = 0; d0 < 4; ++d0) qr[d0] = *reinterpret_cast<const bf16x8*>(Qw + d0 * 16);
  const int sr = tid >> 4, sc = (tid & 15) * 8, vst0 = v_st(sr, sc), vst1 = v_st(32 + sr, sc);
  const int kr = tid >> 3, kc = (tid & 7) * 8, kst = KSWZ(kr, kc * 2);
  const int vb0 = (int)(uintptr_t)V_lds + v_rd_base(lane);
  struct { bf16x8 vs0, vs1, ks0; } sr_[2];
#define KROW(t) ((t) < ntl ? klat + 64 * (t) : kctx + 64 * ((t) - ntl))
#define SLOAD(i, t) do { const long k0_ = KROW(t); sr_[i].vs0 = *reinterpret_cast<const bf16x8*>(&Vb[(k0_ + sr) * LDV + sc]); sr_[i].vs1 = *reinterpret_cast<const bf16x8*>(&Vb[(k0_ + 32 + sr) * LDV + sc]); \
    sr_[i].ks0 = *reinterpret_cast<const bf16x8*>(&Kb[(k0_ + kr) * LDKK + kc]); } while (0)
#define SWRITE(b, i) do { *(bf16x8*)((char*)V_lds + (b) * SHM_V + vst0) = sr_[i].vs0; *(bf16x8*)((char*)V_lds + (b) * SHM_V + vst1) = sr_[i].vs1; \
    *(bf16x8*)((char*)K_lds + (b) * SHM_K + kst) = sr_[i].ks0; } while (0)
#define SWAIT() asm volatile("s_waitcnt vmcnt(3)" ::: "memory")
#define RESC(a) do { if (__any((a) < 1.f)) { if (hi == 0) al_l[r32] = (a); asm volatile("s_waitcnt lgkmcnt(0)" ::: "memory"); \
    _Pragma("unroll") for (int d = 0; d < 4; ++d) _Pragma("unroll") for (int r = 0; r < 16; ++r) o[d][r] *= al_l[crow(r, hi)]; } } while (0)
  f32x16 pA0, pA1, pB0, pB1; float mnA, mnB, alA, alB; bf16x8 pa0, pa1, pa2, pa3;
  constexpr int SE = 0, SO = 1;
  SLOAD(SE, 0); asm volatile("s_waitcnt vmcnt(0)" ::: "memory"); SWRITE(0, SE); __syncthreads();
  qkt(pA0, pA1, K_lds, qr, r32, hi); partialSM(pA0, pA1, m_reg, mnA, alA);
  SLOAD(SO, 1); if (2 < NT) SLOAD(SE, 2);
  SWAIT(); SWRITE(1, SO); __syncthreads();
  for (int j = 1; j + 1 < NT; j += 2) {
    SBAR(); qkt(pB0, pB1, (const unsigned short*)((char*)K_lds + SHM_K), qr, r32, hi);
    finishSM(pA0, pA1, alA, l_reg, pa0, pa1, pa2, pa3); SBAR();
    SLOAD(SO, j + 2); SBAR();
    pv_d0(o, vb0, pa0, pa1, pa2, pa3); partialSM(pB0, pB1, m_reg, mnB, alB);
    __syncthreads(); SWAIT(); SWRITE(0, SE);
    RESC(alB); __syncthreads();
    SBAR(); qkt(pA0, pA1, K_lds, qr, r32, hi);
    finishSM(pB0, pB1, alB, l_reg, pa0, pa1, pa2, pa3); SBAR();
    if (j + 3 < NT) SLOAD(SE, j + 3); SBAR();
    pv_d0(o, vb0 + (int)SHM_V, pa0, pa1, pa2, pa3); partialSM(pA0, pA1, m_reg, mnA, alA);
    __syncthreads(); SWAIT(); SWRITE(1, SO);
    RESC(alA); __syncthreads();
  }
  SBAR(); qkt(pB0, pB1, (const unsigned short*)((char*)K_lds + SHM_K), qr, r32, hi);
  finishSM(pA0, pA1, alA, l_reg, pa0, pa1, pa2, pa3); SBAR();
  pv_d0(o, vb0, pa0, pa1, pa2, pa3); partialSM(pB0, pB1, m_reg, mnB, alB);
  __syncthreads(); RESC(alB);
  finishSM(pB0, pB1, alB, l_reg, pa0, pa1, pa2, pa3); SBAR();
  pv_d0(o, vb0 + (int)SHM_V, pa0, pa1, pa2, pa3);
  if (hi == 0) li_l[r32] = l_reg; asm volatile("s_waitcnt lgkmcnt(0)" ::: "memory");
  float rli[16];
#pragma unroll
  for (int r = 0; r < 16; ++r) rli[r] = __builtin_amdgcn_rcpf(li_l[crow(r, hi)]);
  float* Ow = Ob + (long)(wid * QBLK) * LDO;
#pragma unroll
  for (int r = 0; r < 16; ++r) { int orow = crow(r, hi);
#pragma unroll
    for (int d0 = 0; d0 < 4; ++d0) Ow[(long)orow * LDO + d0 * 32 + r32] = o[d0][r] * rli[r]; }
  __syncthreads();
#undef KROW
#undef SLOAD
#undef SWRITE
#undef SWAIT
#undef RESC
}
#undef KSWZ
#undef SBAR
}

__device__ __forceinline__ void ph_attn(const Args& a, bool ctx_out, char* lds, int widx, int wstride) {
    const unsigned short* QK = (const unsigned short*)(a.ws + WS_QK); const unsigned short* P = (const unsigned short*)(a.ws + WS_P); float* OJ = (float*)(a.ws + WS_OJ);
    const int nunits = ctx_out ? 544 : 512;
    for (int u = widx; u < nunits; u += wstride) {
        int b, hj, qrow0, NT, ntl;
        if (u < 512) { b = u >> 8; hj = (u >> 4) & 15; qrow0 = b * TSEQ + (u & 15) * 256; NT = 68; ntl = 64; }
        else { const int uu = u - 512; b = uu >> 4; hj = uu & 15; qrow0 = NLAT + b * TCTX; NT = 4; ntl = 0; }
        att::attn_unit(QK + (size_t)qrow0 * DM + hj * 64, QK + 1024 + hj * 64, P + P_V2 + (hj >> 1) * 128,
                       OJ + ((size_t)(hj & 1) * MT + qrow0) * 1024 + (hj >> 1) * 128, NT, ntl, b * TSEQ, NLAT + b * TCTX, lds);
    }
}

constexpr int SC_STEP = 768, SC_BLK = 32, SC_BUF = SC_BLK * SC_STEP + 256, SC_Y = 2 * SC_BUF, SC_LDS = SC_Y + 2 * SC_BLK * 64 * 4 + 256;
__device__ __forceinline__ int scan_row(int i, int b, int d) { return i < TCTX ? NLAT + b * TCTX + (d ? TCTX - 1 - i : i) : b * TSEQ + (d ? TSEQ - 1 - (i - TCTX) : (i - TCTX)); }
typedef __amdgpu_buffer_rsrc_t rsrc_t;
typedef short s16x4 __attribute__((ext_vector_type(4)));
typedef __bf16 bf16x2_t __attribute__((ext_vector_type(2)));
typedef float f32x2_t __attribute__((ext_vector_type(2)));
__device__ __forceinline__ unsigned cvtpk_c(float lo, float hi) { f32x2_t v = {lo, hi}; bf16x2_t b = __builtin_convertvector(v, bf16x2_t); return __builtin_bit_cast(unsigned, b); }
__device__ __forceinline__ void scan_fill(rsrc_t LOr, rsrc_t RKr, float kav, LAS unsigned char* buf, int blk, int b, int h, int d, int hw, int lane) {
    const int i0 = blk * SC_BLK, m0 = scan_row(i0, b, d), dir = d ? -1 : 1;
    const int lo0 = (m0 * LOW + 1024 + d * 1024 + h * 64) * 4, lostep = dir * LOW * 4;
    const int rk0 = (m0 * 16 + h) * 512, rkstep = dir * 8192;
    const int inext = i0 + 8 * hw + 8, mn = inext < TCTX + TSEQ ? scan_row(inext, b, d) : m0;
    const int pp = (((lane >> 5) * 4 + ((lane >> 2) & 3)) * 8 + 4 * ((lane >> 4) & 1) + (lane & 3)) * 2;
    float wv[SC_BLK], av[8]; v2u rec[9];
#pragma unroll
    for (int st = 0; st < SC_BLK; ++st) wv[st] = __builtin_bit_cast(float, __builtin_amdgcn_raw_buffer_load_b32(LOr, lane * 4, lo0 + st * lostep, 0));
#pragma unroll
    for (int q = 0; q < 8; ++q) { av[q] = __builtin_bit_cast(float, __builtin_amdgcn_raw_buffer_load_b32(LOr, lane * 4, lo0 + 8192 + (8 * hw + q) * lostep, 0));
        rec[q] = __builtin_amdgcn_raw_buffer_load_b64(RKr, lane * 8, rk0 + (8 * hw + q) * rkstep, 0); }
    rec[8] = __builtin_amdgcn_raw_buffer_load_b64(RKr, lane * 8, (mn * 16 + h) * 512, 0);
    asm volatile("" ::: "memory");
    float g = 1.f;
#pragma unroll
    for (int st = 0; st < SC_BLK; ++st) { if (st < 8 * hw) g *= wv[st]; }
    float gl = 1.f;
#pragma unroll
    for (int st = 0; st < SC_BLK; ++st) gl *= wv[st];
#pragma unroll
    for (int q = 0; q < 8; ++q) {
        const float wq = hw == 0 ? wv[q] : (hw == 1 ? wv[8 + q] : (hw == 2 ? wv[16 + q] : wv[24 + q]));
        g *= wq;
        const float ig = __builtin_amdgcn_rcpf(g);
        const float rv = bflo(rec[q].x), kv = bfhi(rec[q].x), vv = bflo(rec[q].y), kkv = bfhi(rec[q].y), kkn = bfhi(rec[q + 1].y);
        LAS unsigned char* o = buf + (8 * hw + q) * SC_STEP;
        ((LAS unsigned*)o)[lane] = pg8::cvt_pk_bf16(kv * (1.f + (av[q] - 1.f) * kav) * ig, -(kkv * av[q] * ig));
        *(LAS bf16*)(o + 256 + pp) = (bf16)f2bf(kkn * g); *(LAS bf16*)(o + 384 + pp) = (bf16)f2bf(rv * g);
        ((LAS float*)(o + 512))[lane] = vv;
    }
    if (hw == 0) ((LAS float*)(buf + SC_BLK * SC_STEP))[lane] = gl;
}
__device__ __forceinline__ void scan_unit(const Args& a, int l, int u, LAS unsigned char* lds, int tid) {
    const rsrc_t LOr = __builtin_amdgcn_make_buffer_rsrc((void*)(a.ws + WS_R1), 0, MT * LOW * 4, 0x00020000);
    const rsrc_t RKr = __builtin_amdgcn_make_buffer_rsrc((void*)(a.ws + WS_RKVK), 0, MT * 4096 * 2, 0x00020000);
    const rsrc_t YSr = __builtin_amdgcn_make_buffer_rsrc((void*)(a.ws + WS_YS), 0, 2 * MT * 1024 * 4, 0x00020000);
    const int lane = tid & 63, w = __builtin_amdgcn_readfirstlane(tid >> 6), fr = lane & 15, fq = lane >> 4;
    const int b = u >> 5, h = (u >> 1) & 15, d = u & 1;
    const float kav = a.in[I_KA][l * 1024 + h * 64 + lane];
    constexpr int NBLK = (TCTX + TSEQ) / SC_BLK;
    pg8::f32x4 S0 = (pg8::f32x4){0.f, 0.f, 0.f, 0.f}, S1 = S0, S2 = S0, S3 = S0, acc0 = S0, acc1 = S0;
    const unsigned mk0 = fq == 0 ? 0xffffffffu : 0u, mk1 = fq == 1 ? 0xffffffffu : 0u, mk2 = fq == 2 ? 0xffffffffu : 0u, mk3 = fq == 3 ? 0xffffffffu : 0u;
    if (w >= 4) scan_fill(LOr, RKr, kav, lds, 0, b, h, d, w - 4, lane);
    __syncthreads();
    for (int blk = 0; blk < NBLK; ++blk) {
        LAS unsigned char* buf = lds + (blk & 1) * SC_BUF;
        LAS float* yb = (LAS float*)(lds + SC_Y) + (blk & 1) * SC_BLK * 64;
        if (w < 4) {
            const int aoff = 256 + ((fr & 2) ? 128 : 0) + 16 * fq;
            int yoff = 2 * SC_BLK * 64 - (blk & 1) * SC_BLK * 64 + lane;
            unsigned Ua, Ub_; float va, vb_; bf16x8 A0a, A1a, A0b_, A1b_;
#define SC_LOAD(S, st_) do { LAS unsigned char* nb_ = buf + (st_) * SC_STEP; U##S = ((LAS unsigned*)nb_)[lane]; v##S = ((LAS float*)(nb_ + 512))[16 * w + fr]; \
        A0##S = *(const LAS bf16x8*)(nb_ + aoff); A1##S = *(const LAS bf16x8*)(nb_ + aoff + 64); } while (0)
#define SC_DO(S, st_) do { \
        const float sa_ = acc0[0] + acc1[0]; yb[yoff] = acc0[2] + acc1[2]; yoff = (st_) * 64 + 16 * w + fr; \
        const unsigned p_ = cvtpk_c(v##S, sa_); \
        const s16x4 ua_ = __builtin_bit_cast(s16x4, (v2u){U##S, 0u}); \
        S0 = __builtin_amdgcn_mfma_f32_16x16x16bf16_1k(ua_, __builtin_bit_cast(s16x4, (v2u){p_ & mk0, 0u}), S0, 0, 0, 0); \
        S1 = __builtin_amdgcn_mfma_f32_16x16x16bf16_1k(ua_, __builtin_bit_cast(s16x4, (v2u){p_ & mk1, 0u}), S1, 0, 0, 0); \
        S2 = __builtin_amdgcn_mfma_f32_16x16x16bf16_1k(ua_, __builtin_bit_cast(s16x4, (v2u){p_ & mk2, 0u}), S2, 0, 0, 0); \
        S3 = __builtin_amdgcn_mfma_f32_16x16x16bf16_1k(ua_, __builtin_bit_cast(s16x4, (v2u){p_ & mk3, 0u}), S3, 0, 0, 0); \
        v4u p0_, p1_; \
        p0_.x = cvtpk_c(S0[0], S0[1]); p0_.y = cvtpk_c(S0[2], S0[3]); p0_.z = cvtpk_c(S1[0], S1[1]); p0_.w = cvtpk_c(S1[2], S1[3]); \
        p1_.x = cvtpk_c(S2[0], S2[1]); p1_.y = cvtpk_c(S2[2], S2[3]); p1_.z = cvtpk_c(S3[0], S3[1]); p1_.w = cvtpk_c(S3[2], S3[3]); \
        acc0 = __builtin_amdgcn_mfma_f32_16x16x32_bf16(A0##S, __builtin_bit_cast(bf16x8, p0_), (pg8::f32x4){0.f, 0.f, 0.f, 0.f}, 0, 0, 0); \
        acc1 = __builtin_amdgcn_mfma_f32_16x16x32_bf16(A1##S, __builtin_bit_cast(bf16x8, p1_), (pg8::f32x4){0.f, 0.f, 0.f, 0.f}, 0, 0, 0); } while (0)
            SC_LOAD(a, 0);
            for (int st = 0; st < SC_BLK; st += 2) {
                SC_LOAD(b_, st + 1);
                SC_DO(a, st);
                if (st + 2 < SC_BLK) SC_LOAD(a, st + 2);
                SC_DO(b_, st + 1);
            }
#undef SC_LOAD
#undef SC_DO
            { const LAS float* G = (const LAS float*)(buf + SC_BLK * SC_STEP) + 4 * fq;
              S0 = S0 * *(const LAS pg8::f32x4*)(G); S1 = S1 * *(const LAS pg8::f32x4*)(G + 16); S2 = S2 * *(const LAS pg8::f32x4*)(G + 32); S3 = S3 * *(const LAS pg8::f32x4*)(G + 48); }
            yb[yoff] = acc0[2] + acc1[2];
        } else {
            const int hw = w - 4;
            if (blk > 0) { const LAS float* ypb = (const LAS float*)(lds + SC_Y) + ((blk - 1) & 1) * SC_BLK * 64;
                const int mp = scan_row((blk - 1) * SC_BLK, b, d), y0 = ((d * MT + mp) * 1024 + h * 64) * 4, ystep = (d ? -1 : 1) * 4096;
#pragma unroll
                for (int q = 0; q < 8; ++q) __builtin_amdgcn_raw_buffer_store_b32(__builtin_bit_cast(unsigned, ypb[(8 * hw + q) * 64 + lane]), YSr, lane * 4, y0 + (8 * hw + q) * ystep, 0); }
            if (blk + 1 < NBLK) scan_fill(LOr, RKr, kav, lds + ((blk + 1) & 1) * SC_BUF, blk + 1, b, h, d, hw, lane);
        }
        __syncthreads();
    }
    if (w >= 4) { const int hw = w - 4; const LAS float* ypb = (const LAS float*)(lds + SC_Y) + ((NBLK - 1) & 1) * SC_BLK * 64;
        const int mp = scan_row((NBLK - 1) * SC_BLK, b, d), y0 = ((d * MT + mp) * 1024 + h * 64) * 4, ystep = (d ? -1 : 1) * 4096;
#pragma unroll
        for (int q = 0; q < 8; ++q) __builtin_amdgcn_raw_buffer_store_b32(__builtin_bit_cast(unsigned, ypb[(8 * hw + q) * 64 + lane]), YSr, lane * 4, y0 + (8 * hw + q) * ystep, 0); }
    __syncthreads();
}

__device__ __forceinline__ void ph_rwkv_out(const Args& a, int l, int nrows, int gt, int NGT) {
    const float* OJ = (const float*)(a.ws + WS_OJ); bf16* YC = (bf16*)(a.ws + WS_Y3) + (size_t)2 * MT * 1024;
    const float* subln = a.in[I_SUBLN] + l * 128;
    float lam, lam_init;
    { const int lane = threadIdx.x & 63; const float* lv = a.in[I_LAM] + l * 256;
      float l1 = lv[lane] * lv[64 + lane], l2 = lv[128 + lane] * lv[192 + lane]; l1 = wave_sum(l1); l2 = wave_sum(l2);
      lam_init = 0.8f - 0.6f * __expf(-0.3f * (float)l); lam = __expf(l1) - __expf(l2) + lam_init; }
    const float* LO = (const float*)(a.ws + WS_R1); const bf16* RK = (const bf16*)(a.ws + WS_RKVK); const float* YS = (const float*)(a.ws + WS_YS);
    bf16* YB = (bf16*)(a.ws + WS_Y3) + (size_t)MT * 1024;
    const float* ka = a.in[I_KA] + l * 1024; const float* rkw = a.in[I_RK] + l * 1024; const float* lng = a.in[I_LNG] + l * 1024; const float* lnb = a.in[I_LNB] + l * 1024;
    for (int i = gt; i < nrows * 128; i += NGT) {
        const int m = i >> 7, c0 = (i & 127) * 8;
        const f32x4 ya0 = *(const GAS f32x4*)(YS + (size_t)m * 1024 + c0), ya1 = *(const GAS f32x4*)(YS + (size_t)m * 1024 + c0 + 4),
                    yb0 = *(const GAS f32x4*)(YS + ((size_t)MT + m) * 1024 + c0), yb1 = *(const GAS f32x4*)(YS + ((size_t)MT + m) * 1024 + c0 + 4);
        const GAS v4u* rp = (const GAS v4u*)(RK + (size_t)m * 4096 + c0 * 4);
        const v4u q0 = rp[0], q1 = rp[1], q2 = rp[2], q3 = rp[3];
        const float* lo = LO + (size_t)m * LOW + c0;
        const f32x4 g0 = *(const GAS f32x4*)lo, g1 = *(const GAS f32x4*)(lo + 4), aa0 = *(const GAS f32x4*)(lo + 3072), aa1 = *(const GAS f32x4*)(lo + 3076), ab0 = *(const GAS f32x4*)(lo + 4096), ab1 = *(const GAS f32x4*)(lo + 4100);
        const f32x4 p0 = *(const GAS f32x4*)(OJ + (size_t)m * 1024 + c0), p1 = *(const GAS f32x4*)(OJ + (size_t)m * 1024 + c0 + 4),
                    o0 = *(const GAS f32x4*)(OJ + ((size_t)MT + m) * 1024 + c0), o1 = *(const GAS f32x4*)(OJ + ((size_t)MT + m) * 1024 + c0 + 4);
        float y[8]; float s1 = 0.f;
        y[0] = ya0.x + yb0.x; y[1] = ya0.y + yb0.y; y[2] = ya0.z + yb0.z; y[3] = ya0.w + yb0.w; y[4] = ya1.x + yb1.x; y[5] = ya1.y + yb1.y; y[6] = ya1.z + yb1.z; y[7] = ya1.w + yb1.w;
#pragma unroll
        for (int e = 0; e < 8; ++e) s1 += y[e];
        s1 += __shfl_xor(s1, 1); s1 += __shfl_xor(s1, 2); s1 += __shfl_xor(s1, 4);
        const float mu = s1 * (1.f / 64.f); float s2 = 0.f;
#pragma unroll
        for (int e = 0; e < 8; ++e) { y[e] -= mu; s2 += y[e] * y[e]; }
        s2 += __shfl_xor(s2, 1); s2 += __shfl_xor(s2, 2); s2 += __shfl_xor(s2, 4);
        const float rstd = 1.f / sqrtf(s2 * (1.f / 64.f) + 64e-5f);
        float r[8], k[8], v[8];
        r[0] = bflo(q0.x); k[0] = bfhi(q0.x); v[0] = bflo(q0.y); r[1] = bflo(q0.z); k[1] = bfhi(q0.z); v[1] = bflo(q0.w);
        r[2] = bflo(q1.x); k[2] = bfhi(q1.x); v[2] = bflo(q1.y); r[3] = bflo(q1.z); k[3] = bfhi(q1.z); v[3] = bflo(q1.w);
        r[4] = bflo(q2.x); k[4] = bfhi(q2.x); v[4] = bflo(q2.y); r[5] = bflo(q2.z); k[5] = bfhi(q2.z); v[5] = bflo(q2.w);
        r[6] = bflo(q3.x); k[6] = bfhi(q3.x); v[6] = bflo(q3.y); r[7] = bflo(q3.z); k[7] = bfhi(q3.z); v[7] = bflo(q3.w);
        const float am[8] = {0.5f * (aa0.x + ab0.x), 0.5f * (aa0.y + ab0.y), 0.5f * (aa0.z + ab0.z), 0.5f * (aa0.w + ab0.w), 0.5f * (aa1.x + ab1.x), 0.5f * (aa1.y + ab1.y), 0.5f * (aa1.z + ab1.z), 0.5f * (aa1.w + ab1.w)};
        const float gv[8] = {g0.x, g0.y, g0.z, g0.w, g1.x, g1.y, g1.z, g1.w};
        float rk = 0.f;
#pragma unroll
        for (int e = 0; e < 8; ++e) { const int c = c0 + e; rk += r[e] * (k[e] * (1.f + (am[e] - 1.f) * ka[c])) * rkw[c]; }
        rk += __shfl_xor(rk, 1); rk += __shfl_xor(rk, 2); rk += __shfl_xor(rk, 4);
        float o[8];
#pragma unroll
        for (int e = 0; e < 8; ++e) { const int c = c0 + e; o[e] = (y[e] * rstd * lng[c] + lnb[c] + rk * v[e]) * gv[e]; }
        *(GAS v4u*)(YB + (size_t)m * 1024 + c0) = pack8(o);
        { float d[8]; d[0] = p0.x - lam * o0.x; d[1] = p0.y - lam * o0.y; d[2] = p0.z - lam * o0.z; d[3] = p0.w - lam * o0.w; d[4] = p1.x - lam * o1.x; d[5] = p1.y - lam * o1.y; d[6] = p1.z - lam * o1.z; d[7] = p1.w - lam * o1.w;
          float ss = 0.f;
#pragma unroll
          for (int e = 0; e < 8; ++e) ss += d[e] * d[e];
          ss += __shfl_xor(ss, 1); ss += __shfl_xor(ss, 2); ss += __shfl_xor(ss, 4); ss += __shfl_xor(ss, 8);
          const float rinv = (1.f - lam_init) / sqrtf(ss * (1.f / 128.f) + 1e-6f);
#pragma unroll
          for (int e = 0; e < 8; ++e) d[e] = d[e] * rinv * subln[(c0 & 127) + e];
          *(GAS v4u*)(YC + (size_t)m * 1024 + c0) = pack8(d); }
    }
}

constexpr int PH_PER_LAYER = 13, NPH = 1 + NLAYER * PH_PER_LAYER;
#define IN(k) (lo <= (k) && (k) < hi)
#define SEAM(k) do { if (IN(k) && IN((k) + 1)) xcd_barrier(bar); } while (0)
#ifndef ONLY_PH
#define ONLY_PH -1
#endif
#define INL(k) ((ONLY_PH < 0 || ONLY_PH == (k)) && IN(pb + (k)))
#define SEAML(k) SEAM(pb + (k))
#ifndef PROBE_REP
#define PROBE_REP 0
#endif
#define REPL(k) for (int rep_ = 0; rep_ < (((PROBE_REP) >> (k)) & 1) + 1; ++rep_)
template <int l> __device__ __forceinline__ void layer_body(const Args& args, LAS unsigned char* lds, unsigned char* lds_raw, unsigned char* ws, const XcdBarrier& bar, int lo, int hi, int tid, int lane, int G, int bx, int vcu, int gw, int NGW, int gt, int NGT) {
        const int pb = 1 + l * PH_PER_LAYER;
        const bool last = (l == NLAYER - 1);
        float* XS = (float*)(ws + WS_XS); float* PART = (float*)(ws + WS_PART);
        const float* mods = (const float*)(ws + WS_MODS) + (size_t)l * 3 * NMOD * DM;
        const float* normg = args.in[I_NORMG] + (size_t)l * 3 * DM;
        pg8::bf16_t* XN = (pg8::bf16_t*)(ws + WS_XN);
        pg8::bf16_t* Hb = (pg8::bf16_t*)(ws + WS_R1);
        const float* xl0 = (l == 0) ? args.in[I_X] : XS; const float* xc0 = (l == 0) ? args.in[I_CTX] : XS + (size_t)NLAT * DM;

        if (INL(0)) REPL(0) ph_norm(xl0, xc0, normg, mods, 0, (bf16*)XN, XS, l == 0 ? nullptr : PART, 16, MT, gw, NGW, lane);
        SEAML(0);
        if (INL(1)) REPL(1) { pg8::Gemm g{XN, (const pg8::bf16_t*)(ws + WS_WF1 + (size_t)(l * 2 + 0) * SZ_WF1), MT, FF2, DM}; pg8::StaticOrder S; S.init(MT, FF2, G, bx);
            pg8::EpiSwiglu E{Hb, FF}; pg8::gemm_phase<pg8::EpiSwiglu, pg8::StaticOrder, true, true>(lds, g, S, E); }
        SEAML(1);
        if (INL(2)) REPL(2) { pg8::Gemm g{Hb, (const pg8::bf16_t*)(ws + WS_WF2 + (size_t)(l * 2 + 0) * SZ_WF2), MT, DM, FF}; pg8::SplitCtxOrder S{G, vcu, NLAT / 256, NCTX / 256, 16, FF / 64};
            pg8::EpiResid E{xl0, (long)((xc0 - (size_t)NLAT * DM) - xl0), XS, 0L, mods + 2 * DM, NMOD * DM, 0.5f, NLAT / 256, TSEQ / 256, PART, NCTX};
            pg8::gemm_phase<pg8::EpiResid, pg8::SplitCtxOrder, true, true>(lds, g, S, E); }
        SEAML(2);
        if (INL(3)) REPL(3) ph_norm(XS, XS + (size_t)NLAT * DM, normg + DM, mods, 3, (bf16*)XN, XS, PART, 16, MT, gw, NGW, lane);
        SEAML(3);
        if (INL(4)) REPL(4) { pg8::Gemm g{XN, (const pg8::bf16_t*)(ws + WS_WIN + (size_t)l * SZ_WIN), MT, PROJP, DM}; pg8::StaticOrder S; S.init(MT, PROJP, G, bx);
            pg8::EpiProj E{(pg8::bf16_t*)(ws + WS_P), PROJP, (pg8::bf16_t*)(ws + WS_ACT), (pg8::bf16_t*)(ws + WS_QK), args.in[I_QN] + l * 64, args.in[I_KN] + l * 64, (const float*)(ws + WS_ROPE), NLAT, TSEQ};
            pg8::gemm_phase<pg8::EpiProj, pg8::StaticOrder, true, true>(lds, g, S, E); }
        SEAML(4);
        if (INL(5)) REPL(5) { pg8::Gemm g{(const pg8::bf16_t*)(ws + WS_ACT), (const pg8::bf16_t*)(ws + WS_WLO + (size_t)l * SZ_WLO), MT, LOW, ACTW}; pg8::LoraOrder S; S.init(MT, LOW, G, bx);
            pg8::EpiLora E{(float*)(ws + WS_R1), args.in[I_W0] + l * 2048, args.in[I_A0] + l * 2048}; pg8::gemm_phase<pg8::EpiLora, pg8::LoraOrder, true, true>(lds, g, S, E);
            ph_e1(args, l, gt, NGT); }
        SEAML(5);
        if (INL(6)) REPL(6) {
            if (bx < 64) scan_unit(args, l, bx, lds, tid);
            else { ph_attn(args, !last, (char*)lds_raw, bx - 64, G - 64); __syncthreads(); ph_gmlp(args, l, lds, tid, bx - 64, G - 64); }
        }
        SEAML(6);
        if (INL(7)) REPL(7) ph_rwkv_out(args, l, last ? NLAT : MT, gt, NGT);
        SEAML(7);
        if (INL(8)) REPL(8) { pg8::Gemm g{(const pg8::bf16_t*)(ws + WS_Y3), (const pg8::bf16_t*)(ws + WS_WBR + (size_t)l * SZ_WBR), 3 * MT, 3 * DM, 1024}; pg8::MergeOrder S{G, bx, MT / 256, last ? NLAT / 256 : MT / 256};
            pg8::EpiMerge E{(const pg8::bf16_t*)(ws + WS_P) + P_GATE2, PROJP, args.in[I_BGATE] + (size_t)l * 3 * DM, (float*)(ws + WS_YS), XN, MT / 256};
            pg8::gemm_phase<pg8::EpiMerge, pg8::MergeOrder, true, true>(lds, g, S, E); }
        SEAML(8);
        if (INL(9)) REPL(9) { pg8::Gemm g{XN, (const pg8::bf16_t*)(ws + WS_WOUT + (size_t)l * SZ_WOUT), MT, DM, DM}; pg8::SplitCtxOrder S{G, vcu, NLAT / 256, last ? 0 : NCTX / 256, 8, DM / 64};
            pg8::EpiResid E{XS, 0L, XS, 0L, mods + 5 * DM, NMOD * DM, 1.0f, NLAT / 256, TSEQ / 256, PART, NCTX};
            pg8::gemm_phase<pg8::EpiResid, pg8::SplitCtxOrder, true, true>(lds, g, S, E); }
        SEAML(9);
        if (INL(10)) REPL(10) ph_norm(XS, XS + (size_t)NLAT * DM, normg + 2 * DM, mods, 6, (bf16*)XN, XS, PART, 8, last ? NLAT : MT, gw, NGW, lane);
        SEAML(10);
        if (INL(11)) REPL(11) { pg8::Gemm g{XN, (const pg8::bf16_t*)(ws + WS_WF1 + (size_t)(l * 2 + 1) * SZ_WF1), MT, FF2, DM}; pg8::StaticOrder S; S.init(last ? NLAT : MT, FF2, G, bx);
            pg8::EpiSwiglu E{Hb, FF}; pg8::gemm_phase<pg8::EpiSwiglu, pg8::StaticOrder, true, true>(lds, g, S, E); }
        SEAML(11);
        if (INL(12)) REPL(12) { pg8::Gemm g{Hb, (const pg8::bf16_t*)(ws + WS_WF2 + (size_t)(l * 2 + 1) * SZ_WF2), MT, DM, FF}; pg8::SplitCtxOrder S{G, vcu, NLAT / 256, last ? 0 : NCTX / 256, 16, FF / 64};
            pg8::EpiResid E{XS, 0L, last ? args.out : XS, 0L, mods + 8 * DM, NMOD * DM, 0.5f, NLAT / 256, TSEQ / 256, PART, NCTX};
            pg8::gemm_phase<pg8::EpiResid, pg8::SplitCtxOrder, true, true>(lds, g, S, E); }
        SEAML(12);
    }
__global__ void __launch_bounds__(NTHR, 2) fwd(Args args) {
    extern __shared__ __attribute__((aligned(16))) unsigned char lds_raw[];
    LAS unsigned char* lds = (LAS unsigned char*)lds_raw;
    const int tid = threadIdx.x, lane = tid & 63, wave = __builtin_amdgcn_readfirstlane(tid >> 6);
    const int G = gridDim.x; const int bx = blockIdx.x; const int vcu = (G % 8 == 0) ? (bx % 8) * (G / 8) + bx / 8 : bx;
    const int gw = vcu * NWAVES + wave, NGW = G * NWAVES, gt = vcu * NTHR + tid, NGT = G * NTHR;
    unsigned char* ws = args.ws;
    volatile LAS unsigned* MISC = (volatile LAS unsigned*)(lds + MISC_OFF);
    for (int u = tid; u < (LDS_BYTES - LDSCTL_OFF) / 4; u += NTHR) ((LAS unsigned*)(lds + LDSCTL_OFF))[u] = 0u;
    __syncthreads();
    const int lo = args.ph_lo, hi = args.ph_hi;
    const bool multi = (hi - lo) > 1;
    XcdBarrier bar; bar.bar = (unsigned*)(ws + WS_CTL) + CW_BAR; bar.x = 0; bar.st = nullptr;
    if (multi) bar = xcd_barrier_post((unsigned*)(ws + WS_CTL) + CW_BAR, MISC + 8);

    if ((ONLY_PH < 0 || ONLY_PH == 100) && IN(0)) REPL(16) {
        ph_ada(args, 0, lds, tid, vcu, G); __syncthreads(); ph_ada(args, 1, lds, tid, vcu, G); __syncthreads(); ph_weights(args, 0, lds, tid, vcu, G); ph_weights(args, 1, lds, tid, vcu, G); ph_small(args, tid, vcu, G); }
    SEAM(0);

    layer_body<0>(args, lds, lds_raw, ws, bar, lo, hi, tid, lane, G, bx, vcu, gw, NGW, gt, NGT);
    layer_body<1>(args, lds, lds_raw, ws, bar, lo, hi, tid, lane, G, bx, vcu, gw, NGW, gt, NGT);
#undef IN
#undef SEAM
}

#ifndef MK_PER_PHASE
#define MK_PER_PHASE 0
#endif
extern "C" void kernel_launch(void* const* d_in, const int* in_sizes, int n_in, void* d_out, int out_size, void* d_ws, size_t ws_size, hipStream_t stream) {
    static int grid = 0;
    if (grid == 0) {
        if (n_in != 31 || in_sizes[0] != NLAT * DM || out_size != NLAT * DM || ws_size < WS_END) {
            fprintf(stderr, "kernel_launch: unexpected shapes: n_in %d in0 %d out %d ws %zu (need %zu); nothing launched\n", n_in, n_in > 0 ? in_sizes[0] : -1, out_size, ws_size, (size_t)WS_END); grid = -1; return; }
        int dev = 0, cus = 0, per_cu = 0;
        if (hipGetDevice(&dev) != hipSuccess || hipDeviceGetAttribute(&cus, hipDeviceAttributeMultiprocessorCount, dev) != hipSuccess) { grid = -1; return; }
        if (hipFuncSetAttribute((const void*)fwd, hipFuncAttributeMaxDynamicSharedMemorySize, LDS_BYTES) != hipSuccess) { fprintf(stderr, "kernel_launch: hipFuncSetAttribute failed\n"); grid = -1; return; }
        if (hipOccupancyMaxActiveBlocksPerMultiprocessor(&per_cu, (const void*)fwd, NTHR, LDS_BYTES) != hipSuccess || per_cu < 1) fprintf(stderr, "kernel_launch: occupancy query says %d\n", per_cu);
        (void)hipGetLastError();
        grid = cus;
    }
    if (grid < 0) return;
    (void)hipMemsetAsync((char*)d_ws + WS_CTL, 0, CTL_ZERO_BYTES, stream);
    Args a{};
    for (int i = 0; i < 31; ++i) a.in[i] = (const float*)d_in[i];
    a.out = (float*)d_out; a.ws = (unsigned char*)d_ws;
#if MK_PER_PHASE
    for (int p = 0; p < NPH; ++p) { a.ph_lo = p; a.ph_hi = p + 1; hipLaunchKernelGGL(fwd, dim3(grid), dim3(NTHR), LDS_BYTES, stream, a); }
#else
    a.ph_lo = 0; a.ph_hi = NPH; hipLaunchKernelGGL(fwd, dim3(grid), dim3(NTHR), LDS_BYTES, stream, a);
#endif
}
```

Before: 5.636 ms.

## Store intermediate buffers in bf16 instead of fp32 across phases

Converts several fp32 workspace intermediates to bf16: split-K partial sums, LoRA decay/gate outputs, attention output, and scan outputs. All producer and consumer kernels are updated together. The decay is now stored pre-exp and the exp2 is applied in the scan loader. This halves memory traffic for these buffers but adds bf16 rounding error to partial sums and decay values, which may hurt accuracy. It also bumps a couple of unroll factors.

```diff
diff --git a/kernel.hip b/kernel.hip
--- a/kernel.hip
+++ b/kernel.hip
@@ -57,7 +57,7 @@
 
 struct EpiResid {
     static constexpr bool PERM = true, AFTER_DRAIN = false;
-    const float* xin; long din; float* out; long dout; const float* gvec; int gstride; float scale; int nlat_tiles, tiles_per_set; float* part; int nctx_rows;
+    const float* xin; long din; float* out; long dout; const float* gvec; int gstride; float scale; int nlat_tiles, tiles_per_set; bf16_t* part; int nctx_rows;
     __device__ __forceinline__ void operator()(const f32x4 (&acc)[2][2][4][2], const Unit& u, int wr, int wc, int fr, int fq) const {
         const bool isctx = u.pm >= nlat_tiles;
         const int set = isctx ? 2 : (u.pm / tiles_per_set);
@@ -71,15 +71,15 @@
 #pragma unroll
             for (int n = 0; n < 2; ++n) gg[bj][n] = *(const f32x4*)(gv + colb + bj * HALF + 4 * n) * scale;
         if (u.kn != 0) {
-            float* pp = part + ((size_t)u.aux * (size_t)nctx_rows + (size_t)((u.pm - nlat_tiles) * BM + wr * 64 + fr)) * 2048 + colb;
+            bf16_t* pp = part + ((size_t)u.aux * (size_t)nctx_rows + (size_t)((u.pm - nlat_tiles) * BM + wr * 64 + fr)) * 2048 + colb;
 #pragma unroll
             for (int ai = 0; ai < 2; ++ai)
 #pragma unroll
                 for (int m = 0; m < 4; ++m)
 #pragma unroll
-                    for (int bj = 0; bj < 2; ++bj)
-#pragma unroll
-                        for (int n = 0; n < 2; ++n) *(f32x4*)(pp + (size_t)(ai * HALF + m * 16) * 2048 + bj * HALF + 4 * n) = gg[bj][n] * acc[ai][bj][m][n];
+                    for (int bj = 0; bj < 2; ++bj) { const f32x4 v0 = gg[bj][0] * acc[ai][bj][m][0], v1 = gg[bj][1] * acc[ai][bj][m][1];
+                        u32x4 w; w.x = cvt_pk_bf16(v0[0], v0[1]); w.y = cvt_pk_bf16(v0[2], v0[3]); w.z = cvt_pk_bf16(v1[0], v1[1]); w.w = cvt_pk_bf16(v1[2], v1[3]);
+                        *(u32x4*)(pp + (size_t)(ai * HALF + m * 16) * 2048 + bj * HALF) = w; }
             return;
         }
 #pragma unroll
@@ -212,7 +212,7 @@
 
 struct EpiLora {
     static constexpr bool PERM = true, AFTER_DRAIN = false;
-    float* LO; const float* w0; const float* a0;
+    bf16_t* LO; const float* w0; const float* a0;
     __device__ __forceinline__ void operator()(const f32x4 (&acc)[2][2][4][2], const Unit& u, int wr, int wc, int fr, int fq) const {
         const int sec = u.pn >> 2;
         const int col0 = u.pn * BM + wc * 32 + 8 * fq, row0 = u.pm * BM + wr * 64 + fr, c0 = col0 - sec * 1024;
@@ -221,18 +221,18 @@
         for (int ai = 0; ai < 2; ++ai)
 #pragma unroll
             for (int m = 0; m < 4; ++m) {
-                float* rowp = LO + (size_t)(row0 + ai * HALF + m * 16) * 5120 + col0;
-#pragma unroll
-                for (int bj = 0; bj < 2; ++bj)
-#pragma unroll
-                    for (int n = 0; n < 2; ++n) {
-                        f32x4 v = acc[ai][bj][m][n];
-                        if (sec >= 1) { v = v + *(const f32x4*)(bp + bj * HALF + 4 * n);
-#pragma unroll
-                            for (int e = 0; e < 4; ++e) { const float s = fsigmoid(v[e]); v[e] = (sec <= 2) ? __expf(-0.60653066f * s) : s; }
-                        }
-                        *(f32x4*)(rowp + bj * HALF + 4 * n) = v;
-                    }
+                bf16_t* rowp = LO + (size_t)(row0 + ai * HALF + m * 16) * 5120 + col0;
+#pragma unroll
+                for (int bj = 0; bj < 2; ++bj) {
+                    f32x4 v[2];
+#pragma unroll
+                    for (int n = 0; n < 2; ++n) { v[n] = acc[ai][bj][m][n];
+                        if (sec >= 1) { v[n] = v[n] + *(const f32x4*)(bp + bj * HALF + 4 * n);
+#pragma unroll
+                            for (int e = 0; e < 4; ++e) { const float s = fsigmoid(v[n][e]); v[n][e] = (sec <= 2) ? 0.8750356f * s : s; } } }
+                    u32x4 w; w.x = cvt_pk_bf16(v[0][0], v[0][1]); w.y = cvt_pk_bf16(v[0][2], v[0][3]); w.z = cvt_pk_bf16(v[1][0], v[1][1]); w.w = cvt_pk_bf16(v[1][2], v[1][3]);
+                    *(u32x4*)(rowp + bj * HALF) = w;
+                }
                 asm volatile("" ::: "memory");
             }
     }
@@ -562,7 +562,7 @@
         const float* W = a.in[I_WADA] + (size_t)l * 2048 * 18432 + j;
         float s0 = 0.f, s1 = 0.f, s2 = 0.f;
         const int k0 = wave * 256;
-#pragma unroll 8
+#pragma unroll 16
         for (int k = 0; k < 256; ++k) { const float w = W[(size_t)(k0 + k) * 18432]; s0 += sc[k0 + k] * w; s1 += sc[2048 + k0 + k] * w; s2 += sc[4096 + k0 + k] * w; }
         red[(wave * 3 + 0) * 64 + lane] = s0; red[(wave * 3 + 1) * 64 + lane] = s1; red[(wave * 3 + 2) * 64 + lane] = s2;
         __syncthreads();
@@ -575,7 +575,7 @@
 }
 __device__ __forceinline__ void transpose_item(const float* W, int N, int sc0, bf16* WT, int Kd, int nd0, int k0, LAS float* scr, int lane, bool permq = false) {
     if (sc0 >= 0) {
-#pragma unroll 8
+#pragma unroll
         for (int i = 0; i < 32; ++i) { const int kk = 2 * i + (lane >> 5); scr[kk * 33 + (lane & 31)] = W[(size_t)(k0 + kk) * N + sc0 + (lane & 31)]; }
     } else {
 #pragma unroll 8
@@ -657,7 +657,7 @@
         v2u w; w.x = pk2(o.x, o.y); w.y = pk2(o.z, o.w);
         *(GAS v2u*)(XN + (size_t)m * DM + col) = w; }
 }
-__device__ __forceinline__ void ph_norm(const float* xl, const float* xc, const float* gain, const float* mods  , int si, bf16* XN, float* xs_out, const float* part, int nsplit, int nrows, int gw, int NGW, int lane) {
+__device__ __forceinline__ void ph_norm(const float* xl, const float* xc, const float* gain, const float* mods  , int si, bf16* XN, float* xs_out, const bf16* part, int nsplit, int nrows, int gw, int NGW, int lane) {
     for (int m = gw; m < NLAT; m += 2 * NGW) {
         const int m2 = m + NGW; const bool two = m2 < NLAT;
         f32x4 v[8], u[8];
@@ -676,16 +676,16 @@
         for (int j = 0; j < 8; ++j) v[j] = *(const GAS f32x4*)(xc + (size_t)r * DM + 4 * lane + 256 * j);
         if (part != nullptr)
 #pragma nounroll
-        for (int s = 0; s < nsplit; s += 2) {
-            f32x4 p[2][8];
-#pragma unroll
-            for (int q = 0; q < 2; ++q)
-#pragma unroll
-                for (int j = 0; j < 8; ++j) p[q][j] = *(const GAS f32x4*)(part + ((size_t)(s + q) * NCTX + r) * DM + 4 * lane + 256 * j);
-#pragma unroll
-            for (int q = 0; q < 2; ++q)
-#pragma unroll
-                for (int j = 0; j < 8; ++j) v[j] = v[j] + p[q][j]; }
+        for (int s = 0; s < nsplit; s += 4) {
+            v2u p[4][8];
+#pragma unroll
+            for (int q = 0; q < 4; ++q)
+#pragma unroll
+                for (int j = 0; j < 8; ++j) p[q][j] = *(const GAS v2u*)(part + ((size_t)(s + q) * NCTX + r) * DM + 4 * lane + 256 * j);
+#pragma unroll
+            for (int q = 0; q < 4; ++q)
+#pragma unroll
+                for (int j = 0; j < 8; ++j) { v[j].x += bflo(p[q][j].x); v[j].y += bfhi(p[q][j].x); v[j].z += bflo(p[q][j].y); v[j].w += bfhi(p[q][j].y); } }
 #pragma unroll
         for (int j = 0; j < 8; ++j) *(GAS f32x4*)(xs_out + (size_t)m * DM + 4 * lane + 256 * j) = v[j];
         norm_row_store(v, m, gain, mods, si, XN, lane);
@@ -849,7 +849,7 @@
   pv_one<0>(o[0], vb, pa0, pa1, pa2, pa3); pv_one<1>(o[1], vb, pa0, pa1, pa2, pa3); pv_one<2>(o[2], vb, pa0, pa1, pa2, pa3); pv_one<3>(o[3], vb, pa0, pa1, pa2, pa3);
 }
 __device__ __forceinline__ void attn_unit(const unsigned short* __restrict__ Qb, const unsigned short* __restrict__ Kb, const unsigned short* __restrict__ Vb,
-                                          float* __restrict__ Ob, int NT, int ntl, int klat, int kctx, char* lds) {
+                                          unsigned short* __restrict__ Ob, int NT, int ntl, int klat, int kctx, char* lds) {
   constexpr int LDQ = 2048, LDKK = 2048, LDV = 15104, LDO = 1024;
   const int tid = threadIdx.x, wid = tid >> 6, lane = tid & 63, r32 = lane & 31, hi = lane >> 5;
   unsigned short* V_lds = (unsigned short*)lds; unsigned short* K_lds = (unsigned short*)(lds + 2 * SHM_V);
@@ -900,11 +900,11 @@
   float rli[16];
 #pragma unroll
   for (int r = 0; r < 16; ++r) rli[r] = __builtin_amdgcn_rcpf(li_l[crow(r, hi)]);
-  float* Ow = Ob + (long)(wid * QBLK) * LDO;
+  unsigned short* Ow = Ob + (long)(wid * QBLK) * LDO;
 #pragma unroll
   for (int r = 0; r < 16; ++r) { int orow = crow(r, hi);
 #pragma unroll
-    for (int d0 = 0; d0 < 4; ++d0) Ow[(long)orow * LDO + d0 * 32 + r32] = o[d0][r] * rli[r]; }
+    for (int d0 = 0; d0 < 4; ++d0) Ow[(long)orow * LDO + d0 * 32 + r32] = (unsigned short)(cvtpk(o[d0][r] * rli[r], 0.f) & 0xffffu); }
   __syncthreads();
 #undef KROW
 #undef SLOAD
@@ -917,7 +917,7 @@
 }
 
 __device__ __forceinline__ void ph_attn(const Args& a, bool ctx_out, char* lds, int widx, int wstride) {
-    const unsigned short* QK = (const unsigned short*)(a.ws + WS_QK); const unsigned short* P = (const unsigned short*)(a.ws + WS_P); float* OJ = (float*)(a.ws + WS_OJ);
+    const unsigned short* QK = (const unsigned short*)(a.ws + WS_QK); const unsigned short* P = (const unsigned short*)(a.ws + WS_P); unsigned short* OJ = (unsigned short*)(a.ws + WS_OJ);
     const int nunits = ctx_out ? 544 : 512;
     for (int u = widx; u < nunits; u += wstride) {
         int b, hj, qrow0, NT, ntl;
@@ -937,18 +937,20 @@
 __device__ __forceinline__ unsigned cvtpk_c(float lo, float hi) { f32x2_t v = {lo, hi}; bf16x2_t b = __builtin_convertvector(v, bf16x2_t); return __builtin_bit_cast(unsigned, b); }
 __device__ __forceinline__ void scan_fill(rsrc_t LOr, rsrc_t RKr, float kav, LAS unsigned char* buf, int blk, int b, int h, int d, int hw, int lane) {
     const int i0 = blk * SC_BLK, m0 = scan_row(i0, b, d), dir = d ? -1 : 1;
-    const int lo0 = (m0 * LOW + 1024 + d * 1024 + h * 64) * 4, lostep = dir * LOW * 4;
+    const int lo0 = (m0 * LOW + 1024 + d * 1024 + h * 64) * 2, lostep = dir * LOW * 2;
     const int rk0 = (m0 * 16 + h) * 512, rkstep = dir * 8192;
     const int inext = i0 + 8 * hw + 8, mn = inext < TCTX + TSEQ ? scan_row(inext, b, d) : m0;
     const int pp = (((lane >> 5) * 4 + ((lane >> 2) & 3)) * 8 + 4 * ((lane >> 4) & 1) + (lane & 3)) * 2;
     float wv[SC_BLK], av[8]; v2u rec[9];
 #pragma unroll
-    for (int st = 0; st < SC_BLK; ++st) wv[st] = __builtin_bit_cast(float, __builtin_amdgcn_raw_buffer_load_b32(LOr, lane * 4, lo0 + st * lostep, 0));
-#pragma unroll
-    for (int q = 0; q < 8; ++q) { av[q] = __builtin_bit_cast(float, __builtin_amdgcn_raw_buffer_load_b32(LOr, lane * 4, lo0 + 8192 + (8 * hw + q) * lostep, 0));
+    for (int st = 0; st < SC_BLK; ++st) wv[st] = bf1((bf16)__builtin_amdgcn_raw_buffer_load_b16(LOr, lane * 2, lo0 + st * lostep, 0));
+#pragma unroll
+    for (int q = 0; q < 8; ++q) { av[q] = bf1((bf16)__builtin_amdgcn_raw_buffer_load_b16(LOr, lane * 2, lo0 + 4096 + (8 * hw + q) * lostep, 0));
         rec[q] = __builtin_amdgcn_raw_buffer_load_b64(RKr, lane * 8, rk0 + (8 * hw + q) * rkstep, 0); }
     rec[8] = __builtin_amdgcn_raw_buffer_load_b64(RKr, lane * 8, (mn * 16 + h) * 512, 0);
     asm volatile("" ::: "memory");
+#pragma unroll
+    for (int st = 0; st < SC_BLK; ++st) wv[st] = __builtin_amdgcn_exp2f(-wv[st]);
     float g = 1.f;
 #pragma unroll
     for (int st = 0; st < SC_BLK; ++st) { if (st < 8 * hw) g *= wv[st]; }
@@ -969,9 +971,9 @@
     if (hw == 0) ((LAS float*)(buf + SC_BLK * SC_STEP))[lane] = gl;
 }
 __device__ __forceinline__ void scan_unit(const Args& a, int l, int u, LAS unsigned char* lds, int tid) {
-    const rsrc_t LOr = __builtin_amdgcn_make_buffer_rsrc((void*)(a.ws + WS_R1), 0, MT * LOW * 4, 0x00020000);
+    const rsrc_t LOr = __builtin_amdgcn_make_buffer_rsrc((void*)(a.ws + WS_R1), 0, MT * LOW * 2, 0x00020000);
     const rsrc_t RKr = __builtin_amdgcn_make_buffer_rsrc((void*)(a.ws + WS_RKVK), 0, MT * 4096 * 2, 0x00020000);
-    const rsrc_t YSr = __builtin_amdgcn_make_buffer_rsrc((void*)(a.ws + WS_YS), 0, 2 * MT * 1024 * 4, 0x00020000);
+    const rsrc_t YSr = __builtin_amdgcn_make_buffer_rsrc((void*)(a.ws + WS_YS), 0, 2 * MT * 1024 * 2, 0x00020000);
     const int lane = tid & 63, w = __builtin_amdgcn_readfirstlane(tid >> 6), fr = lane & 15, fq = lane >> 4;
     const int b = u >> 5, h = (u >> 1) & 15, d = u & 1;
     const float kav = a.in[I_KA][l * 1024 + h * 64 + lane];
@@ -1017,42 +1019,43 @@
         } else {
             const int hw = w - 4;
             if (blk > 0) { const LAS float* ypb = (const LAS float*)(lds + SC_Y) + ((blk - 1) & 1) * SC_BLK * 64;
-                const int mp = scan_row((blk - 1) * SC_BLK, b, d), y0 = ((d * MT + mp) * 1024 + h * 64) * 4, ystep = (d ? -1 : 1) * 4096;
-#pragma unroll
-                for (int q = 0; q < 8; ++q) __builtin_amdgcn_raw_buffer_store_b32(__builtin_bit_cast(unsigned, ypb[(8 * hw + q) * 64 + lane]), YSr, lane * 4, y0 + (8 * hw + q) * ystep, 0); }
+                const int mp = scan_row((blk - 1) * SC_BLK, b, d), y0 = ((d * MT + mp) * 1024 + h * 64) * 2, ystep = (d ? -1 : 1) * 2048;
+#pragma unroll
+                for (int q = 0; q < 8; ++q) __builtin_amdgcn_raw_buffer_store_b16((unsigned short)f2bf(ypb[(8 * hw + q) * 64 + lane]), YSr, lane * 2, y0 + (8 * hw + q) * ystep, 0); }
             if (blk + 1 < NBLK) scan_fill(LOr, RKr, kav, lds + ((blk + 1) & 1) * SC_BUF, blk + 1, b, h, d, hw, lane);
         }
         __syncthreads();
     }
     if (w >= 4) { const int hw = w - 4; const LAS float* ypb = (const LAS float*)(lds + SC_Y) + ((NBLK - 1) & 1) * SC_BLK * 64;
-        const int mp = scan_row((NBLK - 1) * SC_BLK, b, d), y0 = ((d * MT + mp) * 1024 + h * 64) * 4, ystep = (d ? -1 : 1) * 4096;
-#pragma unroll
-        for (int q = 0; q < 8; ++q) __builtin_amdgcn_raw_buffer_store_b32(__builtin_bit_cast(unsigned, ypb[(8 * hw + q) * 64 + lane]), YSr, lane * 4, y0 + (8 * hw + q) * ystep, 0); }
+        const int mp = scan_row((NBLK - 1) * SC_BLK, b, d), y0 = ((d * MT + mp) * 1024 + h * 64) * 2, ystep = (d ? -1 : 1) * 2048;
+#pragma unroll
+        for (int q = 0; q < 8; ++q) __builtin_amdgcn_raw_buffer_store_b16((unsigned short)f2bf(ypb[(8 * hw + q) * 64 + lane]), YSr, lane * 2, y0 + (8 * hw + q) * ystep, 0); }
     __syncthreads();
 }
 
 __device__ __forceinline__ void ph_rwkv_out(const Args& a, int l, int nrows, int gt, int NGT) {
-    const float* OJ = (const float*)(a.ws + WS_OJ); bf16* YC = (bf16*)(a.ws + WS_Y3) + (size_t)2 * MT * 1024;
+    const bf16* OJ = (const bf16*)(a.ws + WS_OJ); bf16* YC = (bf16*)(a.ws + WS_Y3) + (size_t)2 * MT * 1024;
     const float* subln = a.in[I_SUBLN] + l * 128;
     float lam, lam_init;
     { const int lane = threadIdx.x & 63; const float* lv = a.in[I_LAM] + l * 256;
       float l1 = lv[lane] * lv[64 + lane], l2 = lv[128 + lane] * lv[192 + lane]; l1 = wave_sum(l1); l2 = wave_sum(l2);
       lam_init = 0.8f - 0.6f * __expf(-0.3f * (float)l); lam = __expf(l1) - __expf(l2) + lam_init; }
-    const float* LO = (const float*)(a.ws + WS_R1); const bf16* RK = (const bf16*)(a.ws + WS_RKVK); const float* YS = (const float*)(a.ws + WS_YS);
+    const bf16* LO = (const bf16*)(a.ws + WS_R1); const bf16* RK = (const bf16*)(a.ws + WS_RKVK); const bf16* YS = (const bf16*)(a.ws + WS_YS);
     bf16* YB = (bf16*)(a.ws + WS_Y3) + (size_t)MT * 1024;
     const float* ka = a.in[I_KA] + l * 1024; const float* rkw = a.in[I_RK] + l * 1024; const float* lng = a.in[I_LNG] + l * 1024; const float* lnb = a.in[I_LNB] + l * 1024;
     for (int i = gt; i < nrows * 128; i += NGT) {
         const int m = i >> 7, c0 = (i & 127) * 8;
-        const f32x4 ya0 = *(const GAS f32x4*)(YS + (size_t)m * 1024 + c0), ya1 = *(const GAS f32x4*)(YS + (size_t)m * 1024 + c0 + 4),
-                    yb0 = *(const GAS f32x4*)(YS + ((size_t)MT + m) * 1024 + c0), yb1 = *(const GAS f32x4*)(YS + ((size_t)MT + m) * 1024 + c0 + 4);
+        const v4u ya = *(const GAS v4u*)(YS + (size_t)m * 1024 + c0), yb = *(const GAS v4u*)(YS + ((size_t)MT + m) * 1024 + c0);
         const GAS v4u* rp = (const GAS v4u*)(RK + (size_t)m * 4096 + c0 * 4);
         const v4u q0 = rp[0], q1 = rp[1], q2 = rp[2], q3 = rp[3];
-        const float* lo = LO + (size_t)m * LOW + c0;
-        const f32x4 g0 = *(const GAS f32x4*)lo, g1 = *(const GAS f32x4*)(lo + 4), aa0 = *(const GAS f32x4*)(lo + 3072), aa1 = *(const GAS f32x4*)(lo + 3076), ab0 = *(const GAS f32x4*)(lo + 4096), ab1 = *(const GAS f32x4*)(lo + 4100);
-        const f32x4 p0 = *(const GAS f32x4*)(OJ + (size_t)m * 1024 + c0), p1 = *(const GAS f32x4*)(OJ + (size_t)m * 1024 + c0 + 4),
-                    o0 = *(const GAS f32x4*)(OJ + ((size_t)MT + m) * 1024 + c0), o1 = *(const GAS f32x4*)(OJ + ((size_t)MT + m) * 1024 + c0 + 4);
+        const bf16* lo = LO + (size_t)m * LOW + c0;
+        const v4u gw_ = *(const GAS v4u*)lo, aw0 = *(const GAS v4u*)(lo + 3072), aw1 = *(const GAS v4u*)(lo + 4096);
+        const v4u pw = *(const GAS v4u*)(OJ + (size_t)m * 1024 + c0), ow = *(const GAS v4u*)(OJ + ((size_t)MT + m) * 1024 + c0);
+        float yA[8], yB[8], gv[8], a0v[8], a1v[8], pv[8], ov[8];
+        unpack8(ya, yA); unpack8(yb, yB); unpack8(gw_, gv); unpack8(aw0, a0v); unpack8(aw1, a1v); unpack8(pw, pv); unpack8(ow, ov);
         float y[8]; float s1 = 0.f;
-        y[0] = ya0.x + yb0.x; y[1] = ya0.y + yb0.y; y[2] = ya0.z + yb0.z; y[3] = ya0.w + yb0.w; y[4] = ya1.x + yb1.x; y[5] = ya1.y + yb1.y; y[6] = ya1.z + yb1.z; y[7] = ya1.w + yb1.w;
+#pragma unroll
+        for (int e = 0; e < 8; ++e) y[e] = yA[e] + yB[e];
 #pragma unroll
         for (int e = 0; e < 8; ++e) s1 += y[e];
         s1 += __shfl_xor(s1, 1); s1 += __shfl_xor(s1, 2); s1 += __shfl_xor(s1, 4);
@@ -1066,8 +1069,9 @@
         r[2] = bflo(q1.x); k[2] = bfhi(q1.x); v[2] = bflo(q1.y); r[3] = bflo(q1.z); k[3] = bfhi(q1.z); v[3] = bflo(q1.w);
         r[4] = bflo(q2.x); k[4] = bfhi(q2.x); v[4] = bflo(q2.y); r[5] = bflo(q2.z); k[5] = bfhi(q2.z); v[5] = bflo(q2.w);
         r[6] = bflo(q3.x); k[6] = bfhi(q3.x); v[6] = bflo(q3.y); r[7] = bflo(q3.z); k[7] = bfhi(q3.z); v[7] = bflo(q3.w);
-        const float am[8] = {0.5f * (aa0.x + ab0.x), 0.5f * (aa0.y + ab0.y), 0.5f * (aa0.z + ab0.z), 0.5f * (aa0.w + ab0.w), 0.5f * (aa1.x + ab1.x), 0.5f * (aa1.y + ab1.y), 0.5f * (aa1.z + ab1.z), 0.5f * (aa1.w + ab1.w)};
-        const float gv[8] = {g0.x, g0.y, g0.z, g0.w, g1.x, g1.y, g1.z, g1.w};
+        float am[8];
+#pragma unroll
+        for (int e = 0; e < 8; ++e) am[e] = 0.5f * (a0v[e] + a1v[e]);
         float rk = 0.f;
 #pragma unroll
         for (int e = 0; e < 8; ++e) { const int c = c0 + e; rk += r[e] * (k[e] * (1.f + (am[e] - 1.f) * ka[c])) * rkw[c]; }
@@ -1076,7 +1080,9 @@
 #pragma unroll
         for (int e = 0; e < 8; ++e) { const int c = c0 + e; o[e] = (y[e] * rstd * lng[c] + lnb[c] + rk * v[e]) * gv[e]; }
         *(GAS v4u*)(YB + (size_t)m * 1024 + c0) = pack8(o);
-        { float d[8]; d[0] = p0.x - lam * o0.x; d[1] = p0.y - lam * o0.y; d[2] = p0.z - lam * o0.z; d[3] = p0.w - lam * o0.w; d[4] = p1.x - lam * o1.x; d[5] = p1.y - lam * o1.y; d[6] = p1.z - lam * o1.z; d[7] = p1.w - lam * o1.w;
+        { float d[8];
+#pragma unroll
+          for (int e = 0; e < 8; ++e) d[e] = pv[e] - lam * ov[e];
           float ss = 0.f;
 #pragma unroll
           for (int e = 0; e < 8; ++e) ss += d[e] * d[e];
@@ -1103,7 +1109,7 @@
 template <int l> __device__ __forceinline__ void layer_body(const Args& args, LAS unsigned char* lds, unsigned char* lds_raw, unsigned char* ws, const XcdBarrier& bar, int lo, int hi, int tid, int lane, int G, int bx, int vcu, int gw, int NGW, int gt, int NGT) {
         const int pb = 1 + l * PH_PER_LAYER;
         const bool last = (l == NLAYER - 1);
-        float* XS = (float*)(ws + WS_XS); float* PART = (float*)(ws + WS_PART);
+        float* XS = (float*)(ws + WS_XS); pg8::bf16_t* PART = (pg8::bf16_t*)(ws + WS_PART);
         const float* mods = (const float*)(ws + WS_MODS) + (size_t)l * 3 * NMOD * DM;
         const float* normg = args.in[I_NORMG] + (size_t)l * 3 * DM;
         pg8::bf16_t* XN = (pg8::bf16_t*)(ws + WS_XN);
@@ -1126,7 +1132,7 @@
             pg8::gemm_phase<pg8::EpiProj, pg8::StaticOrder, true, true>(lds, g, S, E); }
         SEAML(4);
         if (INL(5)) REPL(5) { pg8::Gemm g{(const pg8::bf16_t*)(ws + WS_ACT), (const pg8::bf16_t*)(ws + WS_WLO + (size_t)l * SZ_WLO), MT, LOW, ACTW}; pg8::LoraOrder S; S.init(MT, LOW, G, bx);
-            pg8::EpiLora E{(float*)(ws + WS_R1), args.in[I_W0] + l * 2048, args.in[I_A0] + l * 2048}; pg8::gemm_phase<pg8::EpiLora, pg8::LoraOrder, true, true>(lds, g, S, E);
+            pg8::EpiLora E{(pg8::bf16_t*)(ws + WS_R1), args.in[I_W0] + l * 2048, args.in[I_A0] + l * 2048}; pg8::gemm_phase<pg8::EpiLora, pg8::LoraOrder, true, true>(lds, g, S, E);
             ph_e1(args, l, gt, NGT); }
         SEAML(5);
         if (INL(6)) REPL(6) {
```

Result: faster. 5.505 ms (-2.3%).
